# Kernel tuning notes

Measured on AMD Instinct MI355X. Metric: run time of the kernel, lower is better.

Reference implementation:

```python
"""One conditioned hybrid decoder layer: parallel stick-breaking attention and multi-head latent attention branches.

Inputs:
  x          (BATCH, SEQ, D_MODEL) float32 residual stream
  c          (BATCH, D_MODEL) float32 per-sequence conditioning vector
  positions  (BATCH, SEQ) int32 token positions (rotary phase of the MLA branch)
  per-layer parameters stacked on a leading DEPTH axis, final norm gain (D_MODEL,)
Output:
  (BATCH, SEQ, D_MODEL) final-RMSNormed residual stream.

Per layer: h = adaLN(RMSNorm(x), c); one combined input projection of h is split into
stick-breaking q/k/v + SiLU gate, MLA q-latent / kv-latent / shared rotary key + SiLU gate,
and two per-channel sigmoid merge gates. Each branch output is SiLU-gated, projected to
D_MODEL, the two branches are merged by their sigmoid gates, passed through one output
projection and added to the residual through the adaLN gate.
"""
import math
import jax, jax.numpy as jnp
from jax import lax
import numpy as np

D_MODEL = 1024
BATCH = 4
SEQ = 4096
DEPTH = 1

SB_HEADS = 8
SB_HEAD_DIM = 64
SB_WIDTH = SB_HEADS * SB_HEAD_DIM
MLA_HEADS = 8
MLA_NOPE_DIM = 64
MLA_ROPE_DIM = 32
MLA_V_DIM = 64
MLA_Q_RANK = 384
MLA_KV_RANK = 256
MLA_WIDTH = MLA_HEADS * MLA_V_DIM
MLA_QK_DIM = MLA_NOPE_DIM + MLA_ROPE_DIM

Q_BLOCK = 128
ROPE_BASE = 10000.0
EPS = 1e-6

SPLITS = (SB_WIDTH, SB_WIDTH, SB_WIDTH, SB_WIDTH,
          MLA_Q_RANK, MLA_KV_RANK, MLA_ROPE_DIM, MLA_WIDTH,
          D_MODEL, D_MODEL)
IN_WIDTH = int(sum(SPLITS))
SPLIT_POINTS = tuple(int(v) for v in np.cumsum(SPLITS)[:-1])


def rmsnorm(x, g):
    xf = x.astype(jnp.float32)
    y = xf * lax.rsqrt(jnp.mean(xf * xf, axis=-1, keepdims=True) + EPS)
    return (y * g.astype(jnp.float32)).astype(x.dtype)


def rope(x, positions):
    r = x.shape[-1]
    inv_freq = ROPE_BASE ** (-jnp.arange(0, r, 2, dtype=jnp.float32) / r)
    ang = positions.astype(jnp.float32)[:, :, None, None] * inv_freq
    cos, sin = jnp.cos(ang), jnp.sin(ang)
    xf = x.astype(jnp.float32)
    x1, x2 = xf[..., : r // 2], xf[..., r // 2:]
    return jnp.concatenate([x1 * cos - x2 * sin, x1 * sin + x2 * cos], axis=-1)


def to_blocks(t):
    b, h, s, d = t.shape
    return t.reshape(b, h, s // Q_BLOCK, Q_BLOCK, d).transpose(2, 0, 1, 3, 4)


def from_blocks(t):
    n, b, h, q, d = t.shape
    return t.transpose(1, 2, 0, 3, 4).reshape(b, h, n * q, d)


def stick_breaking_attention(q, k, v):
    s_len = k.shape[2]
    scale = 1.0 / math.sqrt(q.shape[-1])
    key_idx = jnp.arange(s_len)

    def block(args):
        qb, i = args
        z = jnp.einsum('bhqd,bhkd->bhqk', qb, k) * scale
        q_idx = i * Q_BLOCK + jnp.arange(Q_BLOCK)
        strict = key_idx[None, :] < q_idx[:, None]
        log_one_minus = jnp.where(strict, jax.nn.log_sigmoid(-z), 0.0)
        suffix = lax.cumsum(log_one_minus, axis=3, reverse=True) - log_one_minus
        w = jnp.where(strict, jnp.exp(jax.nn.log_sigmoid(z) + suffix), 0.0)
        return jnp.einsum('bhqk,bhkd->bhqd', w, v)

    n_blk = s_len // Q_BLOCK
    out = lax.map(block, (to_blocks(q), jnp.arange(n_blk)))
    return from_blocks(out)


def latent_attention(q_nope, q_pe, k_nope, k_pe, v):
    s_len = k_nope.shape[2]
    scale = 1.0 / math.sqrt(MLA_QK_DIM)
    key_idx = jnp.arange(s_len)

    def block(args):
        qn, qp, i = args
        sc = (jnp.einsum('bhqd,bhkd->bhqk', qn, k_nope)
              + jnp.einsum('bhqr,bkr->bhqk', qp, k_pe)) * scale
        q_idx = i * Q_BLOCK + jnp.arange(Q_BLOCK)
        causal = key_idx[None, :] <= q_idx[:, None]
        p = jax.nn.softmax(jnp.where(causal, sc, -jnp.inf), axis=-1)
        return jnp.einsum('bhqk,bhkd->bhqd', p, v)

    n_blk = s_len // Q_BLOCK
    out = lax.map(block, (to_blocks(q_nope), to_blocks(q_pe), jnp.arange(n_blk)))
    return from_blocks(out)


def split_heads(t, h):
    b, s, w = t.shape
    return t.reshape(b, s, h, w // h).transpose(0, 2, 1, 3)


def merge_heads(t):
    b, h, s, d = t.shape
    return t.transpose(0, 2, 1, 3).reshape(b, s, h * d)


def setup_inputs(seed: int = 0) -> dict:
    key = jax.random.key(seed)
    ks = jax.random.split(key, 16)
    f32 = jnp.float32

    def nrm(k, shape, fan_in, mult=1.0):
        return jax.random.normal(k, shape, f32) * (mult * fan_in ** -0.5)

    x = jax.random.normal(ks[0], (BATCH, SEQ, D_MODEL), f32)
    c = jax.random.normal(ks[1], (BATCH, D_MODEL), f32)
    positions = jnp.broadcast_to(jnp.arange(SEQ, dtype=jnp.int32), (BATCH, SEQ))
    w_ada = nrm(ks[2], (DEPTH, D_MODEL, 3 * D_MODEL), D_MODEL, 0.2)
    b_ada = jax.random.normal(ks[3], (DEPTH, 3 * D_MODEL), f32) * 0.02
    norm_gain = 1.0 + 0.02 * jax.random.normal(ks[4], (DEPTH, D_MODEL), f32)
    w_in = nrm(ks[5], (DEPTH, D_MODEL, IN_WIDTH), D_MODEL)
    q_norm_gain = 1.0 + 0.02 * jax.random.normal(ks[6], (DEPTH, MLA_Q_RANK), f32)
    w_uq = nrm(ks[7], (DEPTH, MLA_Q_RANK, MLA_HEADS * MLA_QK_DIM), MLA_Q_RANK)
    kv_norm_gain = 1.0 + 0.02 * jax.random.normal(ks[8], (DEPTH, MLA_KV_RANK), f32)
    w_ukv = nrm(ks[9], (DEPTH, MLA_KV_RANK, MLA_HEADS * (MLA_NOPE_DIM + MLA_V_DIM)), MLA_KV_RANK)
    w_branch_a = nrm(ks[10], (DEPTH, SB_WIDTH, D_MODEL), SB_WIDTH)
    w_branch_b = nrm(ks[11], (DEPTH, MLA_WIDTH, D_MODEL), MLA_WIDTH)
    w_out = nrm(ks[12], (DEPTH, D_MODEL, D_MODEL), D_MODEL)
    final_norm_gain = 1.0 + 0.02 * jax.random.normal(ks[13], (D_MODEL,), f32)
    return {"x": x, "c": c, "positions": positions, "w_ada": w_ada, "b_ada": b_ada,
            "norm_gain": norm_gain, "w_in": w_in, "q_norm_gain": q_norm_gain, "w_uq": w_uq,
            "kv_norm_gain": kv_norm_gain, "w_ukv": w_ukv, "w_branch_a": w_branch_a,
            "w_branch_b": w_branch_b, "w_out": w_out, "final_norm_gain": final_norm_gain}


def reference(x, c, positions, w_ada, b_ada, norm_gain, w_in, q_norm_gain, w_uq,
              kv_norm_gain, w_ukv, w_branch_a, w_branch_b, w_out, final_norm_gain):
    b, s, _ = x.shape
    f32 = jnp.float32
    for l in range(DEPTH):
        mod = c @ w_ada[l] + b_ada[l]
        shift, scale, gate = jnp.split(mod, 3, axis=-1)
        h = rmsnorm(x, norm_gain[l]) * (1.0 + scale[:, None, :]) + shift[:, None, :]

        proj = h @ w_in[l]
        (sb_q, sb_k, sb_v, sb_z, c_q, c_kv, k_rot, mla_z, g_a, g_b) = jnp.split(proj, SPLIT_POINTS, axis=-1)

        o_a = stick_breaking_attention(split_heads(sb_q, SB_HEADS).astype(f32),
                                       split_heads(sb_k, SB_HEADS).astype(f32),
                                       split_heads(sb_v, SB_HEADS).astype(f32))
        o_a = merge_heads(o_a).astype(x.dtype)
        y_a = (o_a * jax.nn.silu(sb_z)) @ w_branch_a[l]

        q = (rmsnorm(c_q, q_norm_gain[l]) @ w_uq[l]).reshape(b, s, MLA_HEADS, MLA_QK_DIM)
        q_nope = q[..., :MLA_NOPE_DIM].astype(f32)
        q_pe = rope(q[..., MLA_NOPE_DIM:], positions)
        kv = (rmsnorm(c_kv, kv_norm_gain[l]) @ w_ukv[l]).reshape(b, s, MLA_HEADS, MLA_NOPE_DIM + MLA_V_DIM)
        k_nope = kv[..., :MLA_NOPE_DIM].astype(f32)
        v_b = kv[..., MLA_NOPE_DIM:].astype(f32)
        k_pe = rope(k_rot[:, :, None, :], positions)[:, :, 0, :]
        o_b = latent_attention(q_nope.transpose(0, 2, 1, 3), q_pe.transpose(0, 2, 1, 3),
                               k_nope.transpose(0, 2, 1, 3), k_pe, v_b.transpose(0, 2, 1, 3))
        o_b = merge_heads(o_b).astype(x.dtype)
        y_b = (o_b * jax.nn.silu(mla_z)) @ w_branch_b[l]

        merged = jax.nn.sigmoid(g_a) * y_a + jax.nn.sigmoid(g_b) * y_b
        x = x + gate[:, None, :] * (merged @ w_out[l])
    return rmsnorm(x, final_norm_gain)
```

## Files before the change

kernel.hip:

```cpp
#include <hip/hip_runtime.h>
#include <hip/hip_cooperative_groups.h>
#include <stdint.h>
#include <stdio.h>
namespace cg = cooperative_groups;
#ifndef PROBE_DUP
#define PROBE_DUP 0
#endif

#define DI __device__ __forceinline__
typedef unsigned short bf16_t;
typedef __attribute__((ext_vector_type(8))) short bf16x8;
typedef __attribute__((ext_vector_type(4))) short s16x4;
typedef __attribute__((ext_vector_type(16))) float f32x16;
typedef __attribute__((ext_vector_type(2))) float f32x2;
typedef __attribute__((ext_vector_type(2))) __bf16 bf16x2v;
typedef __attribute__((ext_vector_type(4))) unsigned u32x4;
typedef __attribute__((ext_vector_type(2))) unsigned u32x2;
#define MFMA(a, b, c) __builtin_amdgcn_mfma_f32_32x32x16_bf16((a), (b), (c), 0, 0, 0)

constexpr int NTOK = 16384, SEQL = 4096, DM = 1024;
constexpr int INW = 5280, INWP = 5376;
constexpr int NTHREADS = 256;
constexpr float LOG2E = 1.4426950408889634f;
constexpr float QS_SCALE = 0.125f * 1.4426950408889634f;
constexpr float QM_SCALE = 1.4426950408889634f / 9.797958971132712f;
constexpr float EPSN = 1e-6f;

constexpr int XCD_BAR_WORDS_C = 3456;
constexpr size_t al256(size_t v) { return (v + 255) & ~(size_t)255; }
constexpr size_t OFF_counter = 0;
constexpr size_t OFF_bar = OFF_counter + al256(256);
constexpr size_t OFF_MOD = OFF_bar + al256(XCD_BAR_WORDS_C * 4);
constexpr size_t OFF_ROPE = OFF_MOD + al256(4 * 3072 * 4 * 4);
constexpr size_t OFF_SSQ = OFF_ROPE + al256((size_t)NTOK * 32 * 4);
constexpr size_t OFF_Hb = OFF_SSQ + al256((size_t)2 * NTOK * 4);
constexpr size_t OFF_Qmla = OFF_Hb + al256((size_t)NTOK * 1024 * 2);
constexpr size_t OFF_WuqT = OFF_Qmla + al256((size_t)NTOK * 768 * 2);
constexpr size_t OFF_WukvT = OFF_WuqT + al256((size_t)768 * 384 * 2);
constexpr size_t OFF_WaT = OFF_WukvT + al256((size_t)1024 * 256 * 2);
constexpr size_t OFF_WbT = OFF_WaT + al256((size_t)1024 * 512 * 2);
constexpr size_t OFF_WoT = OFF_WbT + al256((size_t)1024 * 512 * 2);
constexpr size_t OFF_Qsb = OFF_WoT + al256((size_t)1024 * 1024 * 2);
constexpr size_t OFF_Ksb = OFF_Qsb + al256((size_t)NTOK * 512 * 2);
constexpr size_t OFF_VTsb = OFF_Ksb + al256((size_t)NTOK * 512 * 2);
constexpr size_t OFF_Zsb = OFF_VTsb + al256((size_t)NTOK * 512 * 2);
constexpr size_t OFF_OAg = OFF_Zsb + al256((size_t)NTOK * 512 * 2);
constexpr size_t OFF_OBg = OFF_OAg + al256((size_t)NTOK * 512 * 2);
constexpr size_t OFF_Zmla = OFF_OBg + al256((size_t)NTOK * 512 * 2);
constexpr size_t OFF_KPE = OFF_Zmla + al256((size_t)NTOK * 512 * 2);
constexpr size_t OFF_Knope = OFF_KPE + al256((size_t)NTOK * 32 * 2);
constexpr size_t OFF_VTmla = OFF_Knope + al256((size_t)NTOK * 512 * 2);
constexpr size_t WS_NEED = OFF_VTmla + al256((size_t)NTOK * 512 * 2);
struct Params {
  const float *x, *c; const int* pos;
  const float *w_ada, *b_ada, *norm_gain, *w_in, *q_gain, *w_uq, *kv_gain, *w_ukv, *w_a, *w_b, *w_out, *fgain;
  float* out;
  char* ws;
  DI int* counter() const { return (int*)(ws + OFF_counter); }
  DI unsigned* bar() const { return (unsigned*)(ws + OFF_bar); }
  DI float* MOD() const { return (float*)(ws + OFF_MOD); }
  DI float* ROPE() const { return (float*)(ws + OFF_ROPE); }
  DI float* SSQ() const { return (float*)(ws + OFF_SSQ); }
  DI bf16_t* Hb() const { return (bf16_t*)(ws + OFF_Hb); }
  DI bf16_t* Qmla() const { return (bf16_t*)(ws + OFF_Qmla); }
  DI bf16_t* WuqT() const { return (bf16_t*)(ws + OFF_WuqT); }
  DI bf16_t* WukvT() const { return (bf16_t*)(ws + OFF_WukvT); }
  DI bf16_t* WaT() const { return (bf16_t*)(ws + OFF_WaT); }
  DI bf16_t* WbT() const { return (bf16_t*)(ws + OFF_WbT); }
  DI bf16_t* WoT() const { return (bf16_t*)(ws + OFF_WoT); }
  DI bf16_t* Qsb() const { return (bf16_t*)(ws + OFF_Qsb); }
  DI bf16_t* Ksb() const { return (bf16_t*)(ws + OFF_Ksb); }
  DI bf16_t* VTsb() const { return (bf16_t*)(ws + OFF_VTsb); }
  DI bf16_t* Zsb() const { return (bf16_t*)(ws + OFF_Zsb); }
  DI bf16_t* OAg() const { return (bf16_t*)(ws + OFF_OAg); }
  DI bf16_t* OBg() const { return (bf16_t*)(ws + OFF_OBg); }
  DI bf16_t* Zmla() const { return (bf16_t*)(ws + OFF_Zmla); }
  DI bf16_t* KPE() const { return (bf16_t*)(ws + OFF_KPE); }
  DI bf16_t* Knope() const { return (bf16_t*)(ws + OFF_Knope); }
  DI bf16_t* VTmla() const { return (bf16_t*)(ws + OFF_VTmla); }
  DI bf16_t* MERGED() const { return Hb(); }
  DI bf16_t* WinT() const { return Qmla(); }
  DI bf16_t* CQ() const { return OAg(); }
  DI bf16_t* CKV() const { return OBg(); }
  DI bf16_t* GA() const { return (bf16_t*)out; }
  DI bf16_t* GB() const { return (bf16_t*)out + (size_t)NTOK * 1024; }
};


__device__ const float c_invfreq[16] = {
  1.0f, 0.5623413251903491f, 0.31622776601683794f, 0.1778279410038923f, 0.1f, 0.05623413251903491f, 0.03162277660168379f,
  0.01778279410038923f, 0.01f, 0.005623413251903491f, 0.0031622776601683794f, 0.001778279410038923f, 0.001f,
  0.0005623413251903491f, 0.00031622776601683794f, 0.0001778279410038923f};

DI unsigned pk2(float a, float b) { f32x2 v = {a, b}; bf16x2v r = __builtin_convertvector(v, bf16x2v); return __builtin_bit_cast(unsigned, r); }
DI bf16_t tobf(float a) { return (bf16_t)(pk2(a, 0.f) & 0xffffu); }
DI float bf2f(unsigned short u) { return __uint_as_float(((unsigned)u) << 16); }
DI bf16x8 pack8(float a0, float a1, float a2, float a3, float a4, float a5, float a6, float a7) {
  u32x4 p; p[0] = pk2(a0, a1); p[1] = pk2(a2, a3); p[2] = pk2(a4, a5); p[3] = pk2(a6, a7);
  return __builtin_bit_cast(bf16x8, p);
}
DI int crow(int reg, int h) { return (reg & 3) + 8 * (reg >> 2) + 4 * h; }
DI int opaque_tid() { int t = threadIdx.x; asm volatile("" : "+v"(t)); return t; }
DI float half_max(float v) {
  unsigned u = __float_as_uint(v);
  auto r = __builtin_amdgcn_permlane32_swap(u, u, false, false);
  return fmaxf(__uint_as_float(r[0]), __uint_as_float(r[1]));
}
DI float half_sum(float v) {
  unsigned u = __float_as_uint(v);
  auto r = __builtin_amdgcn_permlane32_swap(u, u, false, false);
  return __uint_as_float(r[0]) + __uint_as_float(r[1]);
}
DI float sigmoidf_fast(float v) { return __builtin_amdgcn_rcpf(1.f + __builtin_amdgcn_exp2f(-v * LOG2E)); }
DI float siluf_fast(float v) { return v * sigmoidf_fast(v); }

#define XB_TMO      128
#define XB_XCNT(j)  (256  + 64 * (j))
#define XB_XSUB(j)  (1280 + 64 * (j))
#define XB_XGEN(j)  (2304 + 64 * (j))
#define XB_TOP      3328
#define XB_TOPGEN   3392
#define XCD_BAR_WORDS 3456
#define XB_SPIN_CAP (1u << 18)
#define LAS __attribute__((address_space(3)))
DI unsigned xb_ld(unsigned* p)              { return __hip_atomic_load(p, __ATOMIC_RELAXED, __HIP_MEMORY_SCOPE_AGENT); }
DI unsigned xb_add(unsigned* p, unsigned v) { return __hip_atomic_fetch_add(p, v, __ATOMIC_RELAXED, __HIP_MEMORY_SCOPE_AGENT); }
DI unsigned xb_xcc_id() { return (unsigned)__builtin_amdgcn_s_getreg((3 << 11) | 20) & 0xFu; }
#define XB_SPIN(cond, bar) do { unsigned _sp = 0; while (cond) { __builtin_amdgcn_s_sleep(1); \
    if ((++_sp & 255u) == 0u) { if (xb_ld(&(bar)[XB_TMO])) break; if (_sp > XB_SPIN_CAP) { atomicAdd(&(bar)[XB_TMO], 1u); break; } } } } while (0)
struct XcdBarrier { unsigned* bar; unsigned x; volatile LAS unsigned* st; };
DI XcdBarrier xcd_barrier_post(unsigned* bar, volatile LAS unsigned* st) {
  XcdBarrier b; b.bar = bar; b.x = xb_xcc_id(); b.st = st;
  if (threadIdx.x == 0) (void)xb_add(&bar[XB_XCNT(b.x)], 1u);
  return b;
}
DI void xcd_barrier_complete(unsigned* bar, unsigned x, unsigned& nloc, unsigned& nx) {
  const unsigned G = gridDim.x * gridDim.y * gridDim.z;
  unsigned sum, cnt, mine, sp = 0u;
  for (;;) {
    sum = 0u; cnt = 0u; mine = 0u;
#pragma unroll
    for (unsigned j = 0; j < 16; ++j) { const unsigned c = xb_ld(&bar[XB_XCNT(j)]); sum += c; cnt += (c > 0u) ? 1u : 0u; mine = (j == x) ? c : mine; }
    if (sum == G) break;
    __builtin_amdgcn_s_sleep(1);
    if ((++sp & 255u) == 0u) { if (xb_ld(&bar[XB_TMO])) break; if (sp > XB_SPIN_CAP) { atomicAdd(&bar[XB_TMO], 1u); break; } }
  }
  nloc = mine > 0u ? mine : 1u; nx = cnt > 0u ? cnt : 1u;
}
DI void xcd_barrier(unsigned* bar_, volatile LAS unsigned* st_) {
  XcdBarrier b; b.bar = bar_; b.st = st_; b.x = 0;
  asm volatile("s_waitcnt vmcnt(0)" ::: "memory");
  __syncthreads();
  if (threadIdx.x == 0) {
    unsigned* bar = b.bar;
    b.x = xb_xcc_id();
    __builtin_amdgcn_s_waitcnt(0);
    unsigned nloc = b.st[0], nx = b.st[1];
    if (nloc == 0u) { xcd_barrier_complete(bar, b.x, nloc, nx); b.st[0] = nloc; b.st[1] = nx; }
    const unsigned old = xb_add(&bar[XB_XSUB(b.x)], 1u);
    const unsigned gen = old / nloc;
    if (old + 1u == (gen + 1u) * nloc) {
      __builtin_amdgcn_fence(__ATOMIC_RELEASE, "agent");
      asm volatile("s_waitcnt vmcnt(0)" ::: "memory");
      const unsigned og = xb_add(&bar[XB_TOP], 1u);
      const unsigned tg = og / nx;
      if (og + 1u == (tg + 1u) * nx) xb_add(&bar[XB_TOPGEN], 1u);
      else XB_SPIN(xb_ld(&bar[XB_TOPGEN]) == tg, bar);
      __builtin_amdgcn_fence(__ATOMIC_ACQUIRE, "agent");
      xb_add(&bar[XB_XGEN(b.x)], 1u);
      asm volatile("s_waitcnt vmcnt(0)" ::: "memory");
    } else {
      XB_SPIN(xb_ld(&bar[XB_XGEN(b.x)]) == gen, bar);
      __builtin_amdgcn_fence(__ATOMIC_ACQUIRE, "agent");
      asm volatile("s_waitcnt vmcnt(0)" ::: "memory");
    }
  }
  __syncthreads();
}

constexpr int GSTR = 72;
constexpr int GBUF = 128 * GSTR;
constexpr int SMEM_BYTES = 4 * GBUF * 2 + 1024;

#ifndef GEMM_GLDS
#define GEMM_GLDS 1
#endif
#if GEMM_GLDS
template <bool ROWSS>
DI void gemm_mainloop(const bf16_t* __restrict__ A, int lda, const bf16_t* __restrict__ B, int ldb, int K,
                      bf16_t* sA_, bf16_t* sB_, f32x16 (&acc)[2][2], float* rs) {
  char* smem = (char*)sA_;
  const int tid = opaque_tid(), lane = tid & 63, w = tid >> 6;
  const int wm = w >> 1, wn = w & 1, r = lane & 31, hh = lane >> 5;
  const int lr = lane >> 3, cp = lane & 7;
  const int cl = cp ^ (((w & 1) << 2) + (lr >> 1));
  const unsigned voA = (unsigned)((w * 8 + lr) * lda + cl * 8) * 2u, voB = (unsigned)((w * 8 + lr) * ldb + cl * 8) * 2u;
  const char* Ab = (const char*)A;
  const char* Bb = (const char*)B;
  const int nk = K >> 6;
  char* sw = smem + __builtin_amdgcn_readfirstlane(w) * 1024;
#define GL_STAGE(buf, ko)                                                                                                \
  { _Pragma("unroll") for (int i_ = 0; i_ < 4; ++i_) {                                                                   \
      __builtin_amdgcn_global_load_lds((const unsigned*)(Ab + (size_t)(i_ * 32 * lda + (ko)) * 2 + voA),                \
                                       (unsigned*)(sw + (buf) * 32768 + i_ * 4096), 16, 0, 0);                          \
      __builtin_amdgcn_global_load_lds((const unsigned*)(Bb + (size_t)(i_ * 32 * ldb + (ko)) * 2 + voB),                \
                                       (unsigned*)(sw + (buf) * 32768 + 16384 + i_ * 4096), 16, 0, 0); } }
  const int t3 = hh ^ ((r >> 1) & 7);
  const int arow = (wm * 64 + r) * 128, brow = 16384 + (wn * 64 + r) * 128;
  const int c0 = ((0 ^ t3) << 4), c1 = ((2 ^ t3) << 4), c2 = ((4 ^ t3) << 4), c3 = ((6 ^ t3) << 4);
#define GL_KK(bufp, cx)                                                                                                  \
  { const bf16x8 a0 = *(const bf16x8*)((bufp) + arow + (cx)), a1 = *(const bf16x8*)((bufp) + arow + 4096 + (cx));        \
    const bf16x8 b0 = *(const bf16x8*)((bufp) + brow + (cx)), b1 = *(const bf16x8*)((bufp) + brow + 4096 + (cx));        \
    acc[0][0] = MFMA(a0, b0, acc[0][0]); acc[0][1] = MFMA(a0, b1, acc[0][1]);                                            \
    acc[1][0] = MFMA(a1, b0, acc[1][0]); acc[1][1] = MFMA(a1, b1, acc[1][1]); }
  GL_STAGE(0, 0)
  asm volatile("s_waitcnt vmcnt(0)" ::: "memory");
  __syncthreads();
  for (int ks = 0; ks < nk; ++ks) {
    const int cur = ks & 1;
    if (ks + 1 < nk) GL_STAGE(cur ^ 1, (ks + 1) * 64)
    const char* bp = smem + cur * 32768;
    GL_KK(bp, c0) GL_KK(bp, c1) GL_KK(bp, c2) GL_KK(bp, c3)
    asm volatile("s_waitcnt vmcnt(0)" ::: "memory");
    __syncthreads();
  }
#undef GL_STAGE
#undef GL_KK
}
#else
template <bool ROWSS>
DI void gemm_mainloop(const bf16_t* __restrict__ A, int lda, const bf16_t* __restrict__ B, int ldb, int K,
                      bf16_t* sA, bf16_t* sB, f32x16 (&acc)[2][2], float* rs) {
  const int tid = threadIdx.x, lane = tid & 63, w = tid >> 6;
  const int wm = w >> 1, wn = w & 1, r = lane & 31, hh = lane >> 5;
  const int lrow = tid >> 3, lch = tid & 7;
  const char* Ab = (const char*)A;
  const char* Bb = (const char*)B;
  const unsigned voA = (unsigned)(lrow * lda + lch * 8) * 2u, voB = (unsigned)(lrow * ldb + lch * 8) * 2u;
  uint4 xa0, xa1, xa2, xa3, xb0, xb1, xb2, xb3, ya0, ya1, ya2, ya3, yb0, yb1, yb2, yb3;
  float ss0 = 0.f, ss1 = 0.f, ss2 = 0.f, ss3 = 0.f;
  const int nk = K >> 6;
#define G_LD1(base, i, ld, ko, vo) (*(const uint4*)((base) + (size_t)((i) * 32 * (ld) + (ko)) * 2 + (vo)))
#define G_LOAD(P, ko)                                                                                                    \
  { P##a0 = G_LD1(Ab, 0, lda, ko, voA); P##a1 = G_LD1(Ab, 1, lda, ko, voA); P##a2 = G_LD1(Ab, 2, lda, ko, voA); P##a3 = G_LD1(Ab, 3, lda, ko, voA); \
    P##b0 = G_LD1(Bb, 0, ldb, ko, voB); P##b1 = G_LD1(Bb, 1, ldb, ko, voB); P##b2 = G_LD1(Bb, 2, ldb, ko, voB); P##b3 = G_LD1(Bb, 3, ldb, ko, voB); }
#define G_SSQ(v, s) { unsigned u_[4] = {v.x, v.y, v.z, v.w}; _Pragma("unroll") for (int j_ = 0; j_ < 4; ++j_) { \
    const float lo_ = __uint_as_float(u_[j_] << 16), hi_ = __uint_as_float(u_[j_] & 0xffff0000u); s += lo_ * lo_ + hi_ * hi_; } }
#define G_WRITE(P, bufo)                                                                                                 \
  { *(uint4*)(sA + (bufo) + woff) = P##a0; *(uint4*)(sA + (bufo) + woff + 32 * GSTR) = P##a1;                            \
    *(uint4*)(sA + (bufo) + woff + 64 * GSTR) = P##a2; *(uint4*)(sA + (bufo) + woff + 96 * GSTR) = P##a3;                \
    *(uint4*)(sB + (bufo) + woff) = P##b0; *(uint4*)(sB + (bufo) + woff + 32 * GSTR) = P##b1;                            \
    *(uint4*)(sB + (bufo) + woff + 64 * GSTR) = P##b2; *(uint4*)(sB + (bufo) + woff + 96 * GSTR) = P##b3;                \
    if (ROWSS) { G_SSQ(P##a0, ss0) G_SSQ(P##a1, ss1) G_SSQ(P##a2, ss2) G_SSQ(P##a3, ss3) } }
#define G_COMPUTE(bufo)                                                                                                  \
  { const bf16_t* cA = sA + (bufo) + (wm * 64 + r) * GSTR + hh * 8;                                                      \
    const bf16_t* cB = sB + (bufo) + (wn * 64 + r) * GSTR + hh * 8;                                                      \
    _Pragma("unroll") for (int kk = 0; kk < 4; ++kk) {                                                                   \
      const bf16x8 a0 = *(const bf16x8*)(cA + kk * 16), a1 = *(const bf16x8*)(cA + 32 * GSTR + kk * 16);                 \
      const bf16x8 b0 = *(const bf16x8*)(cB + kk * 16), b1 = *(const bf16x8*)(cB + 32 * GSTR + kk * 16);                 \
      acc[0][0] = MFMA(a0, b0, acc[0][0]); acc[0][1] = MFMA(a0, b1, acc[0][1]);                                          \
      acc[1][0] = MFMA(a1, b0, acc[1][0]); acc[1][1] = MFMA(a1, b1, acc[1][1]); } }
  const int woff = lrow * GSTR + lch * 8;
  G_LOAD(x, 0)
  G_LOAD(y, 64)
  G_WRITE(x, 0)
  __syncthreads();
  for (int ks = 0; ks < nk; ks += 2) {
    if (ks + 2 < nk) G_LOAD(x, (ks + 2) * 64)
    G_COMPUTE(0)
    G_WRITE(y, GBUF)
    __syncthreads();
    if (ks + 3 < nk) G_LOAD(y, (ks + 3) * 64)
    G_COMPUTE(GBUF)
    if (ks + 2 < nk) G_WRITE(x, 0)
    __syncthreads();
  }
#undef G_LOAD
#undef G_LD1
#undef G_SSQ
#undef G_WRITE
#undef G_COMPUTE
  if (ROWSS) {
    float sv[4] = {ss0, ss1, ss2, ss3};
#pragma unroll
    for (int i = 0; i < 4; ++i) {
      float v = sv[i];
      v += __shfl_xor(v, 1); v += __shfl_xor(v, 2); v += __shfl_xor(v, 4);
      if (lch == 0) rs[lrow + 32 * i] = __builtin_amdgcn_rsqf(v / (float)K + EPSN);
    }
  }
}

#endif

DI void zero_acc(f32x16 (&acc)[2][2]) {
#pragma unroll
  for (int a = 0; a < 2; ++a)
#pragma unroll
    for (int b = 0; b < 2; ++b)
#pragma unroll
      for (int i = 0; i < 16; ++i) acc[a][b][i] = 0.f;
}

constexpr int CSTR = 132;
DI void acc_to_lds(f32x16 (&acc)[2][2], float* sC) {
  const int lane = threadIdx.x & 63, w = threadIdx.x >> 6;
  const int wm = w >> 1, wn = w & 1, r = lane & 31, hh = lane >> 5;
#pragma unroll
  for (int mt = 0; mt < 2; ++mt)
#pragma unroll
    for (int nt = 0; nt < 2; ++nt)
#pragma unroll
      for (int i = 0; i < 16; ++i) sC[(wm * 64 + mt * 32 + crow(i, hh)) * CSTR + wn * 64 + nt * 32 + r] = acc[mt][nt][i];
}
template <class F>
DI void epi_rows(const float* sC, F f) {
  const int tx = opaque_tid();
#pragma unroll
  for (int i = 0; i < 8; ++i) {
    const int c = tx + 256 * i, row = c >> 4, cc = (c & 15) * 8;
    const float4 a = *(const float4*)(sC + row * CSTR + cc), b = *(const float4*)(sC + row * CSTR + cc + 4);
    const float v[8] = {a.x, a.y, a.z, a.w, b.x, b.y, b.z, b.w};
    f(i, row, cc, v);
  }
}
DI void store8(bf16_t* p, const float (&v)[8]) { *(bf16x8*)p = pack8(v[0], v[1], v[2], v[3], v[4], v[5], v[6], v[7]); }
DI void epi_vt(const float* sC, bf16_t* VT, int m0, int head0, int c0, int ncol_log2) {
  const int b = m0 >> 12, s0 = m0 & 4095;
  const int nitems = 16 << ncol_log2;
  for (int c = opaque_tid(); c < nitems; c += 256) {
    const int col = c & ((1 << ncol_log2) - 1), rc = c >> ncol_log2;
    float v[8];
#pragma unroll
    for (int j = 0; j < 8; ++j) v[j] = sC[(rc * 8 + j) * CSTR + c0 + col];
    const int head = head0 + (col >> 6), d = col & 63;
    store8(VT + ((size_t)((b * 8 + head) * 64 + d)) * SEQL + s0 + rc * 8, v);
  }
}
DI void rope8(const float* sC, const float* ROPE, int tok, int row, int cc, float (&v)[8]) {
  const float* pr = sC + row * CSTR + (cc ^ 16);
  const bool upper = (cc & 16) != 0;
  const int f0 = cc & 15;
  const float* tb = ROPE + (size_t)tok * 32;
#pragma unroll
  for (int j = 0; j < 8; ++j) {
    const float o = pr[j], cs = tb[f0 + j], sn = tb[16 + f0 + j];
    v[j] = upper ? (o * sn + v[j] * cs) : (v[j] * cs - o * sn);
  }
}

DI void wconv_unit(const float* __restrict__ src, int Nsrc, int K, bf16_t* __restrict__ dst, const float* __restrict__ gain, int ng, int kg, int mode, float* tile) {
  const int tid = threadIdx.x;
  {
    const int k = tid >> 2, cq = tid & 3;
    const int n = ng * 64 + cq * 16;
    int sc = n;
    if (mode == 1) { sc = (n < 2688) ? n : (n < 5248 ? n + 32 : (n < 5280 ? n - 2560 : -1)); }
    const int kk = kg * 64 + k;
    float4 v[4];
    if (sc >= 0) {
      const float* sp = src + (size_t)kk * Nsrc + sc;
#pragma unroll
      for (int i = 0; i < 4; ++i) v[i] = *(const float4*)(sp + 4 * i);
      if (gain) { const float g = gain[kk];
#pragma unroll
        for (int i = 0; i < 4; ++i) { v[i].x *= g; v[i].y *= g; v[i].z *= g; v[i].w *= g; } }
    } else {
#pragma unroll
      for (int i = 0; i < 4; ++i) v[i] = make_float4(0.f, 0.f, 0.f, 0.f);
    }
    float* tp = tile + k * 65 + cq * 16;
#pragma unroll
    for (int i = 0; i < 4; ++i) { tp[4 * i] = v[i].x; tp[4 * i + 1] = v[i].y; tp[4 * i + 2] = v[i].z; tp[4 * i + 3] = v[i].w; }
  }
  __syncthreads();
  {
    const int n = tid >> 2, kc = tid & 3;
    float o[16];
#pragma unroll
    for (int j = 0; j < 16; ++j) o[j] = tile[(kc * 16 + j) * 65 + n];
    bf16_t* dp = dst + (size_t)(ng * 64 + n) * K + kg * 64 + kc * 16;
    *(bf16x8*)dp = pack8(o[0], o[1], o[2], o[3], o[4], o[5], o[6], o[7]);
    *(bf16x8*)(dp + 8) = pack8(o[8], o[9], o[10], o[11], o[12], o[13], o[14], o[15]);
  }
  __syncthreads();
}

DI void phase_prep(const Params& p, char* smem) {
  const int tid = threadIdx.x;
  if (blockIdx.x == 0 && tid < 16) { p.counter()[tid] = 0; }
  for (int i = blockIdx.x * NTHREADS + tid; i < 2 * NTOK; i += gridDim.x * NTHREADS) p.SSQ()[i] = 0.f;
  constexpr int U_MOD = 96 * 4, U_WIN = 84 * 16, U_WUQ = 12 * 6, U_WUKV = 16 * 4, U_WA = 16 * 8, U_WB = 16 * 8, U_WO = 16 * 16, U_ROPE = 1024;
  constexpr int U_TOTAL = U_MOD + U_ROPE + U_WIN + U_WUQ + U_WUKV + U_WA + U_WB + U_WO;
  float* tile = (float*)smem;
  for (int u = blockIdx.x; u < U_TOTAL; u += gridDim.x) {
    int v = u;
    if (v < U_MOD) {
      const int cg32 = v >> 2, kq = v & 3, n0 = cg32 * 32;
      const int kgp = tid >> 5, col = tid & 31;
      const int kb = kq * 256 + kgp * 32;
      float a0 = 0.f, a1 = 0.f, a2 = 0.f, a3 = 0.f;
      const float* wp = p.w_ada + (size_t)kb * 3072 + n0 + col;
      float wv[32];
#pragma unroll
      for (int kk = 0; kk < 32; ++kk) wv[kk] = wp[(size_t)kk * 3072];
#pragma unroll
      for (int kk = 0; kk < 32; ++kk) {
        a0 += wv[kk] * p.c[kb + kk]; a1 += wv[kk] * p.c[1024 + kb + kk]; a2 += wv[kk] * p.c[2048 + kb + kk]; a3 += wv[kk] * p.c[3072 + kb + kk];
      }
      float* red = (float*)smem;
      red[(kgp * 4 + 0) * 32 + col] = a0; red[(kgp * 4 + 1) * 32 + col] = a1; red[(kgp * 4 + 2) * 32 + col] = a2; red[(kgp * 4 + 3) * 32 + col] = a3;
      __syncthreads();
      if (tid < 128) {
        const int b = tid >> 5, cc = tid & 31;
        float s = (kq == 0) ? p.b_ada[n0 + cc] : 0.f;
#pragma unroll
        for (int g = 0; g < 8; ++g) s += red[(g * 4 + b) * 32 + cc];
        p.MOD()[(size_t)(b * 3072 + n0 + cc) * 4 + kq] = s;
      }
      __syncthreads();
      continue;
    }
    v -= U_MOD;
    if (v < U_WIN) { wconv_unit(p.w_in, INW, 1024, p.WinT(), nullptr, v >> 4, v & 15, 1, tile); continue; }
    v -= U_WIN;
    if (v < U_WUQ) { wconv_unit(p.w_uq, 768, 384, p.WuqT(), p.q_gain, v / 6, v % 6, 0, tile); continue; }
    v -= U_WUQ;
    if (v < U_WUKV) { wconv_unit(p.w_ukv, 1024, 256, p.WukvT(), p.kv_gain, v >> 2, v & 3, 0, tile); continue; }
    v -= U_WUKV;
    if (v < U_WA) { wconv_unit(p.w_a, 1024, 512, p.WaT(), nullptr, v >> 3, v & 7, 0, tile); continue; }
    v -= U_WA;
    if (v < U_WB) { wconv_unit(p.w_b, 1024, 512, p.WbT(), nullptr, v >> 3, v & 7, 0, tile); continue; }
    v -= U_WB;
    if (v < U_WO) { wconv_unit(p.w_out, 1024, 1024, p.WoT(), nullptr, v >> 4, v & 15, 0, tile); continue; }
    v -= U_WO;
    {
      const int idx = v * 256 + tid, tok = idx >> 4, i = idx & 15;
      const float ang = (float)p.pos[tok] * c_invfreq[i];
      double t = (double)ang * 0.15915494309189535;
      t -= rint(t);
      const float tf = (float)t;
      p.ROPE()[(size_t)tok * 32 + i] = __builtin_amdgcn_cosf(tf);
      p.ROPE()[(size_t)tok * 32 + 16 + i] = __builtin_amdgcn_sinf(tf);
    }
  }
}

DI float mod_get(const float* MOD, int b, int n) { const float4 q = *(const float4*)(MOD + (size_t)(b * 3072 + n) * 4); return (q.x + q.y) + (q.z + q.w); }

DI void phase_h(const Params& p, char* smem) {
  const int tid = opaque_tid(), lane = tid & 63, w = tid >> 6;
  float* gs = (float*)smem;
  float* sh = gs + 1024;
  for (int rg = blockIdx.x; rg < NTOK / 32; rg += gridDim.x) {
    const int b = (rg * 32) >> 12;
    __syncthreads();
#pragma unroll
    for (int i = 0; i < 4; ++i) {
      const int k = tid + 256 * i;
      gs[k] = p.norm_gain[k] * (1.f + mod_get(p.MOD(), b, 1024 + k));
      sh[k] = mod_get(p.MOD(), b, k);
    }
    __syncthreads();
#pragma unroll 2
    for (int rr = 0; rr < 8; ++rr) {
      const int row = rg * 32 + w * 8 + rr;
      const float* xr = p.x + (size_t)row * DM;
      float4 v[4];
      float ss = 0.f;
#pragma unroll
      for (int i = 0; i < 2; ++i) {
        const int e = 8 * (lane + 64 * i);
        v[2 * i] = *(const float4*)(xr + e);
        v[2 * i + 1] = *(const float4*)(xr + e + 4);
        ss += v[2 * i].x * v[2 * i].x + v[2 * i].y * v[2 * i].y + v[2 * i].z * v[2 * i].z + v[2 * i].w * v[2 * i].w;
        ss += v[2 * i + 1].x * v[2 * i + 1].x + v[2 * i + 1].y * v[2 * i + 1].y + v[2 * i + 1].z * v[2 * i + 1].z + v[2 * i + 1].w * v[2 * i + 1].w;
      }
#pragma unroll
      for (int o = 32; o >= 1; o >>= 1) ss += __shfl_xor(ss, o);
      const float rn = __builtin_amdgcn_rsqf(ss * (1.f / DM) + EPSN);
#pragma unroll
      for (int i = 0; i < 2; ++i) {
        const int e = 8 * (lane + 64 * i);
        const float4 g0 = *(const float4*)(gs + e), g1 = *(const float4*)(gs + e + 4);
        const float4 s0 = *(const float4*)(sh + e), s1 = *(const float4*)(sh + e + 4);
        *(bf16x8*)(p.Hb() + (size_t)row * DM + e) =
            pack8(v[2 * i].x * rn * g0.x + s0.x, v[2 * i].y * rn * g0.y + s0.y, v[2 * i].z * rn * g0.z + s0.z, v[2 * i].w * rn * g0.w + s0.w,
                  v[2 * i + 1].x * rn * g1.x + s1.x, v[2 * i + 1].y * rn * g1.y + s1.y, v[2 * i + 1].z * rn * g1.z + s1.z, v[2 * i + 1].w * rn * g1.w + s1.w);
      }
    }
  }
  __syncthreads();
}

DI void phase_g1(const Params& p, char* smem, bool do_ssq = true) {
  bf16_t* sA = (bf16_t*)smem;
  bf16_t* sB = sA + 2 * GBUF;
  float* sC = (float*)smem;
  float* rs = (float*)(smem + 4 * GBUF * 2);
  constexpr int NCT = INWP / 128;
  const int ntiles = (NTOK / 128) * NCT;
  const int xq = blockIdx.x & 7, lb = blockIdx.x >> 3, nlb = gridDim.x >> 3;
  const bool xmap = (gridDim.x & 7) == 0;
  for (int t = xmap ? lb : (int)blockIdx.x; t < (xmap ? 16 * NCT : ntiles); t += (xmap ? nlb : (int)gridDim.x)) {
    int rt, ct;
    if (xmap) { const int half = t / (8 * NCT), wv = t % (8 * NCT); ct = wv >> 3; rt = 16 * xq + 8 * half + (wv & 7); }
    else { rt = t / NCT; ct = t % NCT; }
    const int m0 = rt * 128, n0 = ct * 128;
    f32x16 acc[2][2];
    zero_acc(acc);
    gemm_mainloop<false>(p.Hb() + (size_t)m0 * DM, DM, p.WinT() + (size_t)n0 * DM, DM, DM, sA, sB, acc, rs);
    acc_to_lds(acc, sC);
    __syncthreads();
    if (ct < 4) {
      epi_rows(sC, [&](int, int row, int cc, const float (&v)[8]) {
        float o[8];
#pragma unroll
        for (int j = 0; j < 8; ++j) o[j] = v[j] * QS_SCALE;
        store8(p.Qsb() + (size_t)(m0 + row) * 512 + n0 + cc, o); });
    } else if (ct < 8) {
      epi_rows(sC, [&](int, int row, int cc, const float (&v)[8]) { store8(p.Ksb() + (size_t)(m0 + row) * 512 + n0 - 512 + cc, v); });
    } else if (ct < 12) {
      epi_vt(sC, p.VTsb(), m0, (n0 - 1024) >> 6, 0, 7);
    } else if (ct < 16) {
      epi_rows(sC, [&](int, int row, int cc, const float (&v)[8]) {
        float o[8];
#pragma unroll
        for (int j = 0; j < 8; ++j) o[j] = siluf_fast(v[j]);
        store8(p.Zsb() + (size_t)(m0 + row) * 512 + n0 - 1536 + cc, o); });
    } else if (ct < 19) {
      epi_rows(sC, [&](int, int row, int cc, const float (&v)[8]) {
        store8(p.CQ() + (size_t)(m0 + row) * 384 + n0 - 2048 + cc, v);
        float q = 0.f;
#pragma unroll
        for (int j = 0; j < 8; ++j) q += v[j] * v[j];
        q += __shfl_xor(q, 1); q += __shfl_xor(q, 2); q += __shfl_xor(q, 4); q += __shfl_xor(q, 8);
        if (do_ssq && (threadIdx.x & 15) == 0) atomicAdd(p.SSQ() + m0 + row, q); });
    } else if (ct < 21) {
      epi_rows(sC, [&](int, int row, int cc, const float (&v)[8]) {
        store8(p.CKV() + (size_t)(m0 + row) * 256 + n0 - 2432 + cc, v);
        float q = 0.f;
#pragma unroll
        for (int j = 0; j < 8; ++j) q += v[j] * v[j];
        q += __shfl_xor(q, 1); q += __shfl_xor(q, 2); q += __shfl_xor(q, 4); q += __shfl_xor(q, 8);
        if (do_ssq && (threadIdx.x & 15) == 0) atomicAdd(p.SSQ() + NTOK + m0 + row, q); });
    } else if (ct < 25) {
      epi_rows(sC, [&](int, int row, int cc, const float (&v)[8]) {
        float o[8];
#pragma unroll
        for (int j = 0; j < 8; ++j) o[j] = siluf_fast(v[j]);
        store8(p.Zmla() + (size_t)(m0 + row) * 512 + n0 - 2688 + cc, o); });
    } else if (ct < 33) {
      epi_rows(sC, [&](int, int row, int cc, const float (&v)[8]) {
        float o[8];
#pragma unroll
        for (int j = 0; j < 8; ++j) o[j] = sigmoidf_fast(v[j]);
        store8(p.GA() + (size_t)(m0 + row) * 1024 + n0 - 3200 + cc, o); });
    } else if (ct < 41) {
      epi_rows(sC, [&](int, int row, int cc, const float (&v)[8]) {
        float o[8];
#pragma unroll
        for (int j = 0; j < 8; ++j) o[j] = sigmoidf_fast(v[j]);
        store8(p.GB() + (size_t)(m0 + row) * 1024 + n0 - 4224 + cc, o); });
    } else {
      epi_rows(sC, [&](int, int row, int cc, const float (&v)[8]) {
        if (cc < 32) {
          float o[8];
#pragma unroll
          for (int j = 0; j < 8; ++j) o[j] = v[j];
          rope8(sC, p.ROPE(), m0 + row, row, cc, o);
          store8(p.KPE() + (size_t)(m0 + row) * 32 + cc, o);
        } });
    }
    __syncthreads();
  }
}

DI void phase_g2(const Params& p, char* smem) {
  bf16_t* sA = (bf16_t*)smem;
  bf16_t* sB = sA + 2 * GBUF;
  float* sC = (float*)smem;
  float* rs = (float*)(smem + 4 * GBUF * 2);
  constexpr int NQ = 128 * 6, NKV = 128 * 8;
  for (int t = blockIdx.x; t < NQ + NKV; t += gridDim.x) {
    f32x16 acc[2][2];
    zero_acc(acc);
    if (t < NQ) {
      const int rt = t / 6, ct = t % 6, m0 = rt * 128, n0 = ct * 128;
      if (threadIdx.x < 128) rs[threadIdx.x] = __builtin_amdgcn_rsqf(p.SSQ()[m0 + threadIdx.x] * (1.f / 384.f) + EPSN);
      gemm_mainloop<false>(p.CQ() + (size_t)m0 * 384, 384, p.WuqT() + (size_t)n0 * 384, 384, 384, sA, sB, acc, rs);
      acc_to_lds(acc, sC);
      __syncthreads();
      epi_rows(sC, [&](int, int row, int cc, const float (&v)[8]) {
        const int col = n0 + cc;
        float o[8];
#pragma unroll
        for (int j = 0; j < 8; ++j) o[j] = v[j];
        if (((col >> 5) % 3) == 2) rope8(sC, p.ROPE(), m0 + row, row, cc, o);
        const float sc = rs[row] * QM_SCALE;
#pragma unroll
        for (int j = 0; j < 8; ++j) o[j] *= sc;
        store8(p.Qmla() + (size_t)(m0 + row) * 768 + col, o);
      });
    } else {
      const int t2 = t - NQ;
      const int rt = t2 >> 3, head = t2 & 7, m0 = rt * 128, n0 = head * 128;
      if (threadIdx.x < 128) rs[threadIdx.x] = __builtin_amdgcn_rsqf(p.SSQ()[NTOK + m0 + threadIdx.x] * (1.f / 256.f) + EPSN);
      gemm_mainloop<false>(p.CKV() + (size_t)m0 * 256, 256, p.WukvT() + (size_t)n0 * 256, 256, 256, sA, sB, acc, rs);
      acc_to_lds(acc, sC);
      __syncthreads();
      epi_rows(sC, [&](int, int row, int cc, const float (&v)[8]) {
        if (cc < 64) {
          const float sc = rs[row];
          float o[8];
#pragma unroll
          for (int j = 0; j < 8; ++j) o[j] = v[j] * sc;
          store8(p.Knope() + (size_t)(m0 + row) * 512 + head * 64 + cc, o);
        } });
      {
        const int b = m0 >> 12, s0 = m0 & 4095;
        for (int c = opaque_tid(); c < 1024; c += 256) {
          const int col = c & 63, rc = c >> 6;
          float v[8];
#pragma unroll
          for (int j = 0; j < 8; ++j) v[j] = sC[(rc * 8 + j) * CSTR + 64 + col] * rs[rc * 8 + j];
          store8(p.VTmla() + ((size_t)((b * 8 + head) * 64 + col)) * SEQL + s0 + rc * 8, v);
        }
      }
    }
    __syncthreads();
  }
}

constexpr int VSTR = 68;

template <bool MLA>
DI void attn_item(const Params& p, int b, int h, int qb, char* smem) {
  constexpr int DK = MLA ? 96 : 64;
  constexpr int KSTR = MLA ? 104 : 72;
  constexpr int NKS = DK / 16;
  bf16_t* sK = (bf16_t*)smem;
  bf16_t* sV = sK + 2 * 64 * KSTR;
  const int tid = threadIdx.x, lane = tid & 63, w = tid >> 6, r = lane & 31, hh = lane >> 5;
  const int tokb = b * SEQL;
  const int tok0 = tokb + qb * 128;
  const int qw = qb * 128 + w * 32;

  bf16x8 qf[NKS];
  {
    const bf16_t* qptr = MLA ? (p.Qmla() + (size_t)(tok0 + w * 32 + r) * 768 + h * 96 + hh * 8) : (p.Qsb() + (size_t)(tok0 + w * 32 + r) * 512 + h * 64 + hh * 8);
#pragma unroll
    for (int ks = 0; ks < NKS; ++ks) qf[ks] = *(const bf16x8*)(qptr + ks * 16);
  }
  bf16x8 tf[2];
  if (!MLA) {
#pragma unroll
    for (int st = 0; st < 2; ++st)
#pragma unroll
      for (int e = 0; e < 8; ++e) { const int j = 16 * st + 8 * (e >> 2) + 4 * hh + (e & 3); tf[st][e] = (j >= r) ? (short)0x3F80 : (short)0; }
  }

  f32x16 oacc[2];
#pragma unroll
  for (int i = 0; i < 16; ++i) { oacc[0][i] = 0.f; oacc[1][i] = 0.f; }
  float carry = 0.f;
  float mrun = 0.f, lrun = 0.f;

  const bf16_t* Kg = MLA ? p.Knope() : p.Ksb();
  const bf16_t* VTg = (MLA ? p.VTmla() : p.VTsb()) + (size_t)((b * 8 + h) * 64) * SEQL;
  const int nt = 2 * qb + 2;

  uint4 xk0, xk1, xv0, xv1, xp, yk0, yk1, yv0, yv1, yp;
  xp = make_uint4(0, 0, 0, 0); yp = xp;
  const int prow = tid >> 3, pch = tid & 7;
  const bf16_t* kgp = Kg + (size_t)(tokb + prow) * 512 + h * 64 + pch * 8;
  const bf16_t* vgp = VTg + (size_t)prow * SEQL + pch * 8;
  const bf16_t* pgp = p.KPE() + (size_t)(tokb + (tid >> 2)) * 32 + (tid & 3) * 8;
#define ATT_GLOAD(P, kt_)                                                          \
  {                                                                                \
    const int kt__ = (kt_);                                                        \
    P##k0 = *(const uint4*)(kgp + (size_t)(kt__ * 64) * 512);                      \
    P##k1 = *(const uint4*)(kgp + (size_t)(kt__ * 64 + 32) * 512);                 \
    P##v0 = *(const uint4*)(vgp + kt__ * 64);                                      \
    P##v1 = *(const uint4*)(vgp + (size_t)32 * SEQL + kt__ * 64);                  \
    if (MLA) P##p = *(const uint4*)(pgp + (size_t)(kt__ * 64) * 32);               \
  }
#define ATT_SWRITE(P, buf_)                                                        \
  {                                                                                \
    bf16_t* dK = sK + (buf_) * 64 * KSTR;                                          \
    bf16_t* dV = sV + (buf_) * 64 * VSTR;                                          \
    *(uint4*)(dK + prow * KSTR + pch * 8) = P##k0;                                 \
    *(uint4*)(dK + (prow + 32) * KSTR + pch * 8) = P##k1;                          \
    uint2* dv0 = (uint2*)(dV + prow * VSTR + pch * 8);                             \
    dv0[0] = make_uint2(P##v0.x, P##v0.y); dv0[1] = make_uint2(P##v0.z, P##v0.w);  \
    uint2* dv1 = (uint2*)(dV + (prow + 32) * VSTR + pch * 8);                      \
    dv1[0] = make_uint2(P##v1.x, P##v1.y); dv1[1] = make_uint2(P##v1.z, P##v1.w);  \
    if (MLA) *(uint4*)(dK + (tid >> 2) * KSTR + 64 + (tid & 3) * 8) = P##p;        \
  }
#define ATT_KT(i_) (MLA ? (i_) : (nt - 1 - (i_)))

  ATT_GLOAD(x, ATT_KT(0));
  ATT_GLOAD(y, ATT_KT(1));
  ATT_SWRITE(x, 0);
  __syncthreads();
  bool alive = true;
  for (int it0 = 0; alive; it0 += 2) {
#pragma unroll
   for (int half = 0; half < 2; ++half) {
    const int it = it0 + half;
    const int kt = ATT_KT(it);
    const int cur = half;
    const bool more = (it + 1 < nt);
    if (it + 2 < nt) { if (half == 0) ATT_GLOAD(x, ATT_KT(it + 2)) else ATT_GLOAD(y, ATT_KT(it + 2)) }
    const bf16_t* cK = sK + cur * 64 * KSTR;
    const bf16_t* cV = sV + cur * 64 * VSTR;
    if (MLA) {
      if (kt * 64 <= qw + 31) {
        f32x16 s0, s1;
        {
          const float sinit = -mrun;
#pragma unroll
          for (int i = 0; i < 16; ++i) { s0[i] = sinit; s1[i] = sinit; }
        }
        __builtin_amdgcn_s_setprio(1);
#pragma unroll
        for (int ks = 0; ks < NKS; ++ks) {
          const bf16x8 k0 = *(const bf16x8*)(cK + r * KSTR + ks * 16 + hh * 8);
          const bf16x8 k1 = *(const bf16x8*)(cK + (32 + r) * KSTR + ks * 16 + hh * 8);
          s0 = MFMA(k0, qf[ks], s0);
          s1 = MFMA(k1, qf[ks], s1);
        }
        __builtin_amdgcn_s_setprio(0);
        if (kt * 64 + 63 > qw) {
          const int lim = qw + r - kt * 64;
#pragma unroll
          for (int i = 0; i < 16; ++i) { if (crow(i, hh) > lim) s0[i] = -1e30f; if (32 + crow(i, hh) > lim) s1[i] = -1e30f; }
        }
        float m0 = fmaxf(fmaxf(s0[0], s0[1]), s0[2]), m1 = fmaxf(fmaxf(s1[0], s1[1]), s1[2]);
#pragma unroll
        for (int i = 3; i < 15; i += 2) { m0 = fmaxf(fmaxf(m0, s0[i]), s0[i + 1]); m1 = fmaxf(fmaxf(m1, s1[i]), s1[i + 1]); }
        float mloc = fmaxf(fmaxf(m0, s0[15]), fmaxf(m1, s1[15]));
        mloc = half_max(mloc);
        const bool first = (it == 0);
        const float delta = first ? mloc : fmaxf(mloc, 0.f);
        if (first || __builtin_amdgcn_ballot_w64(delta > 0.f) != 0ull) {
          const float alpha = first ? 0.f : __builtin_amdgcn_exp2f(-delta);
          mrun += delta;
          lrun *= alpha;
#pragma unroll
          for (int i = 0; i < 16; ++i) { oacc[0][i] *= alpha; oacc[1][i] *= alpha; s0[i] -= delta; s1[i] -= delta; }
        }
        float ps0 = 0.f, ps1 = 0.f;
#pragma unroll
        for (int i = 0; i < 16; ++i) { s0[i] = __builtin_amdgcn_exp2f(s0[i]); s1[i] = __builtin_amdgcn_exp2f(s1[i]); ps0 += s0[i]; ps1 += s1[i]; }
        lrun += ps0 + ps1;
        bf16x8 pf4[4];
        pf4[0] = pack8(s0[0], s0[1], s0[2], s0[3], s0[4], s0[5], s0[6], s0[7]);
        pf4[1] = pack8(s0[8], s0[9], s0[10], s0[11], s0[12], s0[13], s0[14], s0[15]);
        pf4[2] = pack8(s1[0], s1[1], s1[2], s1[3], s1[4], s1[5], s1[6], s1[7]);
        pf4[3] = pack8(s1[8], s1[9], s1[10], s1[11], s1[12], s1[13], s1[14], s1[15]);
        __builtin_amdgcn_s_setprio(1);
#pragma unroll
        for (int st = 0; st < 4; ++st)
#pragma unroll
          for (int dt = 0; dt < 2; ++dt) {
            const bf16_t* vp = cV + (dt * 32 + r) * VSTR + st * 16 + 4 * hh;
            const s16x4 lo = *(const s16x4*)vp;
            const s16x4 hi = *(const s16x4*)(vp + 8);
            const bf16x8 vf = __builtin_shufflevector(lo, hi, 0, 1, 2, 3, 4, 5, 6, 7);
            oacc[dt] = MFMA(vf, pf4[st], oacc[dt]);
          }
        __builtin_amdgcn_s_setprio(0);
      }
    } else
#pragma unroll
    for (int si = 0; si < 2; ++si) {
      const int sub = MLA ? si : (1 - si);
      const int kb = kt * 64 + sub * 32;
      if (kb > qw) continue;
      const bool diag = (kb == qw);
      f32x16 s;
      {
        const float sinit = MLA ? -mrun : 0.f;
#pragma unroll
        for (int i = 0; i < 16; ++i) s[i] = sinit;
      }
      __builtin_amdgcn_s_setprio(1);
#pragma unroll
      for (int ks = 0; ks < NKS; ++ks) {
        const bf16x8 kf = *(const bf16x8*)(cK + (sub * 32 + r) * KSTR + ks * 16 + hh * 8);
        s = MFMA(kf, qf[ks], s);
      }
      __builtin_amdgcn_s_setprio(0);
      bf16x8 pf[2];
      if (!MLA) {
        float sp[16];
        float tsum = 0.f;
#pragma unroll
        for (int i = 0; i < 16; ++i) {
          const float z = s[i];
          float v = __builtin_amdgcn_logf(1.f + __builtin_amdgcn_exp2f(fminf(z, 126.f)));
          if (diag && !(crow(i, hh) < r)) v = 0.f;
          sp[i] = v;
          tsum += v;
        }
        f32x16 cacc;
#pragma unroll
        for (int i = 0; i < 16; ++i) cacc[i] = carry;
        cacc = MFMA(tf[0], pack8(sp[0], sp[1], sp[2], sp[3], sp[4], sp[5], sp[6], sp[7]), cacc);
        cacc = MFMA(tf[1], pack8(sp[8], sp[9], sp[10], sp[11], sp[12], sp[13], sp[14], sp[15]), cacc);
        float pr[16];
#pragma unroll
        for (int i = 0; i < 16; ++i) {
          float v = __builtin_amdgcn_exp2f(s[i] - cacc[i]);
          if (diag && !(crow(i, hh) < r)) v = 0.f;
          pr[i] = v;
        }
        carry += half_sum(tsum);
        pf[0] = pack8(pr[0], pr[1], pr[2], pr[3], pr[4], pr[5], pr[6], pr[7]);
        pf[1] = pack8(pr[8], pr[9], pr[10], pr[11], pr[12], pr[13], pr[14], pr[15]);
      } else {
        if (diag) {
#pragma unroll
          for (int i = 0; i < 16; ++i) if (!(crow(i, hh) <= r)) s[i] = -1e30f;
        }
        float mloc = fmaxf(fmaxf(s[0], s[1]), s[2]);
#pragma unroll
        for (int i = 3; i < 15; i += 2) mloc = fmaxf(fmaxf(mloc, s[i]), s[i + 1]);
        mloc = fmaxf(mloc, s[15]);
        mloc = half_max(mloc);
        const bool first = (it == 0) && (si == 0);
        const float delta = first ? mloc : fmaxf(mloc, 0.f);
        if (first || __builtin_amdgcn_ballot_w64(delta > 0.f) != 0ull) {
          const float alpha = first ? 0.f : __builtin_amdgcn_exp2f(-delta);
          mrun += delta;
          lrun *= alpha;
#pragma unroll
          for (int i = 0; i < 16; ++i) { oacc[0][i] *= alpha; oacc[1][i] *= alpha; s[i] -= delta; }
        }
        float pr[16];
        float ps0 = 0.f, ps1 = 0.f;
#pragma unroll
        for (int i = 0; i < 16; i += 2) { pr[i] = __builtin_amdgcn_exp2f(s[i]); pr[i + 1] = __builtin_amdgcn_exp2f(s[i + 1]); ps0 += pr[i]; ps1 += pr[i + 1]; }
        lrun += ps0 + ps1;
        pf[0] = pack8(pr[0], pr[1], pr[2], pr[3], pr[4], pr[5], pr[6], pr[7]);
        pf[1] = pack8(pr[8], pr[9], pr[10], pr[11], pr[12], pr[13], pr[14], pr[15]);
      }
      __builtin_amdgcn_s_setprio(1);
#pragma unroll
      for (int dt = 0; dt < 2; ++dt)
#pragma unroll
        for (int st = 0; st < 2; ++st) {
          const bf16_t* vp = cV + (dt * 32 + r) * VSTR + sub * 32 + st * 16 + 4 * hh;
          const s16x4 lo = *(const s16x4*)vp;
          const s16x4 hi = *(const s16x4*)(vp + 8);
          const bf16x8 vf = __builtin_shufflevector(lo, hi, 0, 1, 2, 3, 4, 5, 6, 7);
          oacc[dt] = MFMA(vf, pf[st], oacc[dt]);
        }
      __builtin_amdgcn_s_setprio(0);
    }
    if (more) { if (half == 0) ATT_SWRITE(y, 1) else ATT_SWRITE(x, 0) }
    if (!MLA) {
      int* flg = (int*)(smem + SMEM_BYTES - 64) + (it & 1) * 4;
      const bool wok = (__builtin_amdgcn_ballot_w64(carry >= 160.f) == ~0ull);
      if (lane == 0) flg[w] = wok ? 1 : 0;
      __syncthreads();
      alive = more && ((flg[0] & flg[1] & flg[2] & flg[3]) == 0);
    } else {
      __syncthreads();
      alive = more;
    }
    if (!alive) break;
   }
  }
#undef ATT_GLOAD
#undef ATT_SWRITE
#undef ATT_KT
  float inv = 1.f;
  if (MLA) { const float lt = half_sum(lrun); inv = 1.f / lt; }
  const int tok = tok0 + w * 32 + r;
  const bf16_t* zg = (MLA ? p.Zmla() : p.Zsb()) + (size_t)tok * 512 + h * 64;
  bf16_t* og = (MLA ? p.OBg() : p.OAg()) + (size_t)tok * 512 + h * 64;
#pragma unroll
  for (int dt = 0; dt < 2; ++dt)
#pragma unroll
    for (int g = 0; g < 4; ++g) {
      const int d = dt * 32 + 8 * g + 4 * hh;
      const u32x2 zz = *(const u32x2*)(zg + d);
      const float z0 = __uint_as_float(zz[0] << 16), z1 = __uint_as_float(zz[0] & 0xffff0000u);
      const float z2 = __uint_as_float(zz[1] << 16), z3 = __uint_as_float(zz[1] & 0xffff0000u);
      u32x2 o;
      o[0] = pk2(oacc[dt][4 * g] * inv * z0, oacc[dt][4 * g + 1] * inv * z1);
      o[1] = pk2(oacc[dt][4 * g + 2] * inv * z2, oacc[dt][4 * g + 3] * inv * z3);
      *(u32x2*)(og + d) = o;
    }
}

DI void phase_attn(const Params& p, char* smem, int cbase, int only) {
  int* s_item = (int*)(smem + SMEM_BYTES - 16);
  const int q0 = blockIdx.x & 7;
  int qi = 0;
  for (;;) {
    if (threadIdx.x == 0) {
      int item = -1;
      while (qi < 8) {
        const int q = (q0 + qi) & 7;
        const int idx = atomicAdd(p.counter() + cbase + q, 1);
        if (idx < 256) { item = q * 256 + idx; break; }
        ++qi;
      }
      *s_item = item;
    }
    __syncthreads();
    const int item = *s_item;
    __syncthreads();
    if (item < 0) break;
    const int q = item >> 8, idx = item & 255;
    const int i2 = idx & 127;
    const int bh = q + 8 * (i2 & 3);
    const int qb = 31 - (i2 >> 2);
    if (idx < 128) { if (only != 2) attn_item<true>(p, bh >> 3, bh & 7, qb, smem); }
    else { if (only != 1) attn_item<false>(p, bh >> 3, bh & 7, qb, smem); }
  }
}

DI void phase_g3(const Params& p, char* smem) {
  bf16_t* sA = (bf16_t*)smem;
  bf16_t* sB = sA + 2 * GBUF;
  float* sC = (float*)smem;
  float* rs = (float*)(smem + 4 * GBUF * 2);
  const int xq = blockIdx.x & 7, lb = blockIdx.x >> 3, nlb = gridDim.x >> 3;
  const bool xmap = (gridDim.x & 7) == 0;
  for (int t = xmap ? lb : (int)blockIdx.x; t < (xmap ? 128 : 1024); t += (xmap ? nlb : (int)gridDim.x)) {
    const int rt = xmap ? (16 * xq + 8 * (t >> 6) + (t & 7)) : (t >> 3), ct = xmap ? ((t >> 3) & 7) : (t & 7);
    const int m0 = rt * 128, n0 = ct * 128;
    f32x16 acc[2][2];
    zero_acc(acc);
    gemm_mainloop<false>(p.OAg() + (size_t)m0 * 512, 512, p.WaT() + (size_t)n0 * 512, 512, 512, sA, sB, acc, rs);
    acc_to_lds(acc, sC);
    __syncthreads();
    const int txo = opaque_tid();
#pragma unroll
    for (int i = 0; i < 8; ++i) {
      const int c = txo + 256 * i, row = c >> 4, cc = (c & 15) * 8;
      const u32x4 g = *(const u32x4*)(p.GA() + (size_t)(m0 + row) * 1024 + n0 + cc);
      const float4 a = *(const float4*)(sC + row * CSTR + cc), b = *(const float4*)(sC + row * CSTR + cc + 4);
      u32x4 y;
      y[0] = pk2(a.x * __uint_as_float(g[0] << 16), a.y * __uint_as_float(g[0] & 0xffff0000u));
      y[1] = pk2(a.z * __uint_as_float(g[1] << 16), a.w * __uint_as_float(g[1] & 0xffff0000u));
      y[2] = pk2(b.x * __uint_as_float(g[2] << 16), b.y * __uint_as_float(g[2] & 0xffff0000u));
      y[3] = pk2(b.z * __uint_as_float(g[3] << 16), b.w * __uint_as_float(g[3] & 0xffff0000u));
      *(u32x4*)(p.MERGED() + (size_t)(m0 + row) * 1024 + n0 + cc) = y;
    }
    __syncthreads();
    zero_acc(acc);
    gemm_mainloop<false>(p.OBg() + (size_t)m0 * 512, 512, p.WbT() + (size_t)n0 * 512, 512, 512, sA, sB, acc, rs);
    acc_to_lds(acc, sC);
    __syncthreads();
    const int txo2 = opaque_tid();
#pragma unroll
    for (int i = 0; i < 8; ++i) {
      const int c = txo2 + 256 * i, row = c >> 4, cc = (c & 15) * 8;
      const u32x4 g = *(const u32x4*)(p.GB() + (size_t)(m0 + row) * 1024 + n0 + cc);
      const u32x4 yv = *(const u32x4*)(p.MERGED() + (size_t)(m0 + row) * 1024 + n0 + cc);
      const float4 a = *(const float4*)(sC + row * CSTR + cc), b = *(const float4*)(sC + row * CSTR + cc + 4);
      u32x4 o;
      o[0] = pk2(__uint_as_float(yv[0] << 16) + a.x * __uint_as_float(g[0] << 16), __uint_as_float(yv[0] & 0xffff0000u) + a.y * __uint_as_float(g[0] & 0xffff0000u));
      o[1] = pk2(__uint_as_float(yv[1] << 16) + a.z * __uint_as_float(g[1] << 16), __uint_as_float(yv[1] & 0xffff0000u) + a.w * __uint_as_float(g[1] & 0xffff0000u));
      o[2] = pk2(__uint_as_float(yv[2] << 16) + b.x * __uint_as_float(g[2] << 16), __uint_as_float(yv[2] & 0xffff0000u) + b.y * __uint_as_float(g[2] & 0xffff0000u));
      o[3] = pk2(__uint_as_float(yv[3] << 16) + b.z * __uint_as_float(g[3] << 16), __uint_as_float(yv[3] & 0xffff0000u) + b.w * __uint_as_float(g[3] & 0xffff0000u));
      *(u32x4*)(p.MERGED() + (size_t)(m0 + row) * 1024 + n0 + cc) = o;
    }
    __syncthreads();
  }
}

DI void phase_g4(const Params& p, char* smem) {
  bf16_t* sA = (bf16_t*)smem;
  bf16_t* sB = sA + 2 * GBUF;
  float* sC = (float*)smem;
  float* rs = (float*)(smem + 4 * GBUF * 2);
  const int xq = blockIdx.x & 7, lb = blockIdx.x >> 3, nlb = gridDim.x >> 3;
  const bool xmap = (gridDim.x & 7) == 0;
  for (int t = xmap ? lb : (int)blockIdx.x; t < (xmap ? 128 : 1024); t += (xmap ? nlb : (int)gridDim.x)) {
    const int rt = xmap ? (16 * xq + 8 * (t >> 6) + (t & 7)) : (t >> 3), ct = xmap ? ((t >> 3) & 7) : (t & 7);
    const int m0 = rt * 128, n0 = ct * 128;
    f32x16 acc[2][2];
    zero_acc(acc);
    if (threadIdx.x < 128) rs[threadIdx.x] = mod_get(p.MOD(), m0 >> 12, 2048 + n0 + threadIdx.x);
    gemm_mainloop<false>(p.MERGED() + (size_t)m0 * 1024, 1024, p.WoT() + (size_t)n0 * 1024, 1024, 1024, sA, sB, acc, rs);
    acc_to_lds(acc, sC);
    __syncthreads();
    const int txo = opaque_tid();
#pragma unroll
    for (int i = 0; i < 8; ++i) {
      const int c = txo + 256 * i, row = c >> 4, cc = (c & 15) * 8;
      const size_t go = (size_t)(m0 + row) * 1024 + n0 + cc;
      const float4 x0 = *(const float4*)(p.x + go), x1 = *(const float4*)(p.x + go + 4);
      const float4 a = *(const float4*)(sC + row * CSTR + cc), b = *(const float4*)(sC + row * CSTR + cc + 4);
      const float4 g0 = *(const float4*)(rs + cc), g1 = *(const float4*)(rs + cc + 4);
      float4 o0, o1;
      o0.x = x0.x + g0.x * a.x; o0.y = x0.y + g0.y * a.y; o0.z = x0.z + g0.z * a.z; o0.w = x0.w + g0.w * a.w;
      o1.x = x1.x + g1.x * b.x; o1.y = x1.y + g1.y * b.y; o1.z = x1.z + g1.z * b.z; o1.w = x1.w + g1.w * b.w;
      *(float4*)(p.out + go) = o0;
      *(float4*)(p.out + go + 4) = o1;
    }
    __syncthreads();
  }
}

DI void phase_final(const Params& p) {
  const int lane = threadIdx.x & 63, w = threadIdx.x >> 6;
  const int gw = blockIdx.x * 4 + w, nw = gridDim.x * 4;
  for (int row = gw; row < NTOK; row += nw) {
    float* xr = p.out + (size_t)row * DM;
    float4 v[4];
    float ss = 0.f;
#pragma unroll
    for (int i = 0; i < 4; ++i) {
      v[i] = *(const float4*)(xr + 4 * (lane + 64 * i));
      ss += v[i].x * v[i].x + v[i].y * v[i].y + v[i].z * v[i].z + v[i].w * v[i].w;
    }
#pragma unroll
    for (int o = 32; o >= 1; o >>= 1) ss += __shfl_xor(ss, o);
    const float rn = __builtin_amdgcn_rsqf(ss * (1.f / DM) + EPSN);
#pragma unroll
    for (int i = 0; i < 4; ++i) {
      const int e = 4 * (lane + 64 * i);
      const float4 g = *(const float4*)(p.fgain + e);
      float4 o;
      o.x = v[i].x * rn * g.x; o.y = v[i].y * rn * g.y; o.z = v[i].z * rn * g.z; o.w = v[i].w * rn * g.w;
      *(float4*)(xr + e) = o;
    }
  }
}

template <int PH>
__global__ void __launch_bounds__(NTHREADS, 2) mega_kernel(Params p) {
  __shared__ __attribute__((aligned(16))) char smem[SMEM_BYTES];
  if (PH < 0) {
    if (p.ws == nullptr) cg::this_grid().sync();
    volatile LAS unsigned* xst = (volatile LAS unsigned*)(smem + SMEM_BYTES - 32);
    if (threadIdx.x == 0) { xst[0] = 0u; xst[1] = 0u; }
    __syncthreads();
    (void)xcd_barrier_post(p.bar(), xst);
    phase_prep(p, smem); xcd_barrier(p.bar(), (volatile LAS unsigned*)(smem + SMEM_BYTES - 32));
#if PROBE_DUP == 4
    phase_prep(p, smem); xcd_barrier(p.bar(), (volatile LAS unsigned*)(smem + SMEM_BYTES - 32));
#endif
    phase_h(p, smem); xcd_barrier(p.bar(), (volatile LAS unsigned*)(smem + SMEM_BYTES - 32));
#if PROBE_DUP == 5
    phase_h(p, smem); xcd_barrier(p.bar(), (volatile LAS unsigned*)(smem + SMEM_BYTES - 32));
#endif
    phase_g1(p, smem); xcd_barrier(p.bar(), (volatile LAS unsigned*)(smem + SMEM_BYTES - 32));
#if PROBE_DUP == 1
    phase_g1(p, smem, false); xcd_barrier(p.bar(), (volatile LAS unsigned*)(smem + SMEM_BYTES - 32));
#endif
    phase_g2(p, smem); xcd_barrier(p.bar(), (volatile LAS unsigned*)(smem + SMEM_BYTES - 32));
#if PROBE_DUP == 8
    phase_g2(p, smem); xcd_barrier(p.bar(), (volatile LAS unsigned*)(smem + SMEM_BYTES - 32));
#endif
    phase_attn(p, smem, 0, 0); xcd_barrier(p.bar(), (volatile LAS unsigned*)(smem + SMEM_BYTES - 32));
#if PROBE_DUP == 2
    phase_attn(p, smem, 8, 1); xcd_barrier(p.bar(), (volatile LAS unsigned*)(smem + SMEM_BYTES - 32));
#endif
#if PROBE_DUP == 3
    phase_attn(p, smem, 8, 2); xcd_barrier(p.bar(), (volatile LAS unsigned*)(smem + SMEM_BYTES - 32));
#endif
    phase_g3(p, smem); xcd_barrier(p.bar(), (volatile LAS unsigned*)(smem + SMEM_BYTES - 32));
#if PROBE_DUP == 6
    phase_g3(p, smem); xcd_barrier(p.bar(), (volatile LAS unsigned*)(smem + SMEM_BYTES - 32));
#endif
    phase_g4(p, smem); xcd_barrier(p.bar(), (volatile LAS unsigned*)(smem + SMEM_BYTES - 32));
#if PROBE_DUP == 7
    phase_g4(p, smem); xcd_barrier(p.bar(), (volatile LAS unsigned*)(smem + SMEM_BYTES - 32));
#endif
    phase_final(p);
  } else {
    if (PH == 0) phase_prep(p, smem);
    if (PH == 1) phase_h(p, smem);
    if (PH == 2) phase_g1(p, smem);
    if (PH == 3) phase_g2(p, smem);
    if (PH == 4) phase_attn(p, smem, 0, 0);
    if (PH == 5) phase_g3(p, smem);
    if (PH == 6) phase_g4(p, smem);
    if (PH == 7) phase_final(p);
  }
}

#ifndef PROBE_DUP
#define PROBE_DUP 0
#endif
#ifndef MK_SPLIT
#define MK_SPLIT 0
#endif

extern "C" void kernel_launch(void* const* d_in, const int* in_sizes, int n_in, void* d_out, int out_size, void* d_ws, size_t ws_size, hipStream_t stream) {
  Params p{};
  p.x = (const float*)d_in[0]; p.c = (const float*)d_in[1]; p.pos = (const int*)d_in[2];
  p.w_ada = (const float*)d_in[3]; p.b_ada = (const float*)d_in[4]; p.norm_gain = (const float*)d_in[5];
  p.w_in = (const float*)d_in[6]; p.q_gain = (const float*)d_in[7]; p.w_uq = (const float*)d_in[8];
  p.kv_gain = (const float*)d_in[9]; p.w_ukv = (const float*)d_in[10]; p.w_a = (const float*)d_in[11];
  p.w_b = (const float*)d_in[12]; p.w_out = (const float*)d_in[13]; p.fgain = (const float*)d_in[14];
  p.out = (float*)d_out;
  p.ws = (char*)d_ws;
  if (WS_NEED > ws_size) { fprintf(stderr, "workspace too small: need %zu have %zu\n", (size_t)WS_NEED, ws_size); return; }

  static int grid_blocks = 0;
  if (!grid_blocks) {
    int dev = 0, cus = 0, per_cu = 0;
    hipGetDevice(&dev);
    hipDeviceGetAttribute(&cus, hipDeviceAttributeMultiprocessorCount, dev);
    hipOccupancyMaxActiveBlocksPerMultiprocessor(&per_cu, mega_kernel<-1>, NTHREADS, 0);
    if (per_cu > 2) per_cu = 2;
    if (per_cu < 1) per_cu = 1;
    grid_blocks = cus * per_cu;
  }
#if MK_SPLIT
  mega_kernel<0><<<grid_blocks, NTHREADS, 0, stream>>>(p);
  mega_kernel<1><<<grid_blocks, NTHREADS, 0, stream>>>(p);
  mega_kernel<2><<<grid_blocks, NTHREADS, 0, stream>>>(p);
  mega_kernel<3><<<grid_blocks, NTHREADS, 0, stream>>>(p);
  mega_kernel<4><<<grid_blocks, NTHREADS, 0, stream>>>(p);
  mega_kernel<5><<<grid_blocks, NTHREADS, 0, stream>>>(p);
  mega_kernel<6><<<grid_blocks, NTHREADS, 0, stream>>>(p);
  mega_kernel<7><<<grid_blocks, NTHREADS, 0, stream>>>(p);
#else
  hipMemsetAsync((char*)d_ws + OFF_bar, 0, XCD_BAR_WORDS * 4, stream);
  void* args[] = {&p};
  hipError_t e = hipLaunchCooperativeKernel((void*)mega_kernel<-1>, dim3(grid_blocks), dim3(NTHREADS), args, 0, stream);
  if (e != hipSuccess) fprintf(stderr, "cooperative launch failed: %s (grid %d)\n", hipGetErrorString(e), grid_blocks);
#endif
}
```

Baseline: 721.5 us.

## Switch GEMM phases to 256x256 tiles with 512-thread blocks and 16x16x32 MFMA

Replaces the 128x128 double-buffered GEMM mainloop with a 256x256 tile per block: 8 waves, four LDS stage buffers and a hand-scheduled ping-pong pipeline of global_load_lds staging, priority-boosted 16x16x32 MFMAs and explicit barriers. Block size doubles to 512 threads at one block per CU, and the prep, epilogue and final-norm phases are adapted to the new thread count. The aim is more operand reuse per byte loaded and better overlap of loads with MFMA. The cost is much larger LDS use and four epilogue passes per tile through LDS, and the other phases now run at lower block-level occupancy.

```diff
diff --git a/kernel.hip b/kernel.hip
--- a/kernel.hip
+++ b/kernel.hip
@@ -16,11 +16,12 @@
 typedef __attribute__((ext_vector_type(2))) __bf16 bf16x2v;
 typedef __attribute__((ext_vector_type(4))) unsigned u32x4;
 typedef __attribute__((ext_vector_type(2))) unsigned u32x2;
+typedef __attribute__((ext_vector_type(4))) float f32x4;
 #define MFMA(a, b, c) __builtin_amdgcn_mfma_f32_32x32x16_bf16((a), (b), (c), 0, 0, 0)
 
 constexpr int NTOK = 16384, SEQL = 4096, DM = 1024;
 constexpr int INW = 5280, INWP = 5376;
-constexpr int NTHREADS = 256;
+constexpr int NTHREADS = 512;
 constexpr float LOG2E = 1.4426950408889634f;
 constexpr float QS_SCALE = 0.125f * 1.4426950408889634f;
 constexpr float QM_SCALE = 1.4426950408889634f / 9.797958971132712f;
@@ -180,145 +181,117 @@
 
 constexpr int GSTR = 72;
 constexpr int GBUF = 128 * GSTR;
-constexpr int SMEM_BYTES = 4 * GBUF * 2 + 1024;
-
-#ifndef GEMM_GLDS
-#define GEMM_GLDS 1
-#endif
-#if GEMM_GLDS
-template <bool ROWSS>
-DI void gemm_mainloop(const bf16_t* __restrict__ A, int lda, const bf16_t* __restrict__ B, int ldb, int K,
-                      bf16_t* sA_, bf16_t* sB_, f32x16 (&acc)[2][2], float* rs) {
-  char* smem = (char*)sA_;
-  const int tid = opaque_tid(), lane = tid & 63, w = tid >> 6;
-  const int wm = w >> 1, wn = w & 1, r = lane & 31, hh = lane >> 5;
-  const int lr = lane >> 3, cp = lane & 7;
-  const int cl = cp ^ (((w & 1) << 2) + (lr >> 1));
-  const unsigned voA = (unsigned)((w * 8 + lr) * lda + cl * 8) * 2u, voB = (unsigned)((w * 8 + lr) * ldb + cl * 8) * 2u;
-  const char* Ab = (const char*)A;
-  const char* Bb = (const char*)B;
-  const int nk = K >> 6;
-  char* sw = smem + __builtin_amdgcn_readfirstlane(w) * 1024;
-#define GL_STAGE(buf, ko)                                                                                                \
-  { _Pragma("unroll") for (int i_ = 0; i_ < 4; ++i_) {                                                                   \
-      __builtin_amdgcn_global_load_lds((const unsigned*)(Ab + (size_t)(i_ * 32 * lda + (ko)) * 2 + voA),                \
-                                       (unsigned*)(sw + (buf) * 32768 + i_ * 4096), 16, 0, 0);                          \
-      __builtin_amdgcn_global_load_lds((const unsigned*)(Bb + (size_t)(i_ * 32 * ldb + (ko)) * 2 + voB),                \
-                                       (unsigned*)(sw + (buf) * 32768 + 16384 + i_ * 4096), 16, 0, 0); } }
-  const int t3 = hh ^ ((r >> 1) & 7);
-  const int arow = (wm * 64 + r) * 128, brow = 16384 + (wn * 64 + r) * 128;
-  const int c0 = ((0 ^ t3) << 4), c1 = ((2 ^ t3) << 4), c2 = ((4 ^ t3) << 4), c3 = ((6 ^ t3) << 4);
-#define GL_KK(bufp, cx)                                                                                                  \
-  { const bf16x8 a0 = *(const bf16x8*)((bufp) + arow + (cx)), a1 = *(const bf16x8*)((bufp) + arow + 4096 + (cx));        \
-    const bf16x8 b0 = *(const bf16x8*)((bufp) + brow + (cx)), b1 = *(const bf16x8*)((bufp) + brow + 4096 + (cx));        \
-    acc[0][0] = MFMA(a0, b0, acc[0][0]); acc[0][1] = MFMA(a0, b1, acc[0][1]);                                            \
-    acc[1][0] = MFMA(a1, b0, acc[1][0]); acc[1][1] = MFMA(a1, b1, acc[1][1]); }
-  GL_STAGE(0, 0)
-  asm volatile("s_waitcnt vmcnt(0)" ::: "memory");
-  __syncthreads();
-  for (int ks = 0; ks < nk; ++ks) {
-    const int cur = ks & 1;
-    if (ks + 1 < nk) GL_STAGE(cur ^ 1, (ks + 1) * 64)
-    const char* bp = smem + cur * 32768;
-    GL_KK(bp, c0) GL_KK(bp, c1) GL_KK(bp, c2) GL_KK(bp, c3)
-    asm volatile("s_waitcnt vmcnt(0)" ::: "memory");
-    __syncthreads();
-  }
-#undef GL_STAGE
-#undef GL_KK
-}
-#else
-template <bool ROWSS>
-DI void gemm_mainloop(const bf16_t* __restrict__ A, int lda, const bf16_t* __restrict__ B, int ldb, int K,
-                      bf16_t* sA, bf16_t* sB, f32x16 (&acc)[2][2], float* rs) {
-  const int tid = threadIdx.x, lane = tid & 63, w = tid >> 6;
-  const int wm = w >> 1, wn = w & 1, r = lane & 31, hh = lane >> 5;
-  const int lrow = tid >> 3, lch = tid & 7;
-  const char* Ab = (const char*)A;
-  const char* Bb = (const char*)B;
-  const unsigned voA = (unsigned)(lrow * lda + lch * 8) * 2u, voB = (unsigned)(lrow * ldb + lch * 8) * 2u;
-  uint4 xa0, xa1, xa2, xa3, xb0, xb1, xb2, xb3, ya0, ya1, ya2, ya3, yb0, yb1, yb2, yb3;
-  float ss0 = 0.f, ss1 = 0.f, ss2 = 0.f, ss3 = 0.f;
-  const int nk = K >> 6;
-#define G_LD1(base, i, ld, ko, vo) (*(const uint4*)((base) + (size_t)((i) * 32 * (ld) + (ko)) * 2 + (vo)))
-#define G_LOAD(P, ko)                                                                                                    \
-  { P##a0 = G_LD1(Ab, 0, lda, ko, voA); P##a1 = G_LD1(Ab, 1, lda, ko, voA); P##a2 = G_LD1(Ab, 2, lda, ko, voA); P##a3 = G_LD1(Ab, 3, lda, ko, voA); \
-    P##b0 = G_LD1(Bb, 0, ldb, ko, voB); P##b1 = G_LD1(Bb, 1, ldb, ko, voB); P##b2 = G_LD1(Bb, 2, ldb, ko, voB); P##b3 = G_LD1(Bb, 3, ldb, ko, voB); }
-#define G_SSQ(v, s) { unsigned u_[4] = {v.x, v.y, v.z, v.w}; _Pragma("unroll") for (int j_ = 0; j_ < 4; ++j_) { \
-    const float lo_ = __uint_as_float(u_[j_] << 16), hi_ = __uint_as_float(u_[j_] & 0xffff0000u); s += lo_ * lo_ + hi_ * hi_; } }
-#define G_WRITE(P, bufo)                                                                                                 \
-  { *(uint4*)(sA + (bufo) + woff) = P##a0; *(uint4*)(sA + (bufo) + woff + 32 * GSTR) = P##a1;                            \
-    *(uint4*)(sA + (bufo) + woff + 64 * GSTR) = P##a2; *(uint4*)(sA + (bufo) + woff + 96 * GSTR) = P##a3;                \
-    *(uint4*)(sB + (bufo) + woff) = P##b0; *(uint4*)(sB + (bufo) + woff + 32 * GSTR) = P##b1;                            \
-    *(uint4*)(sB + (bufo) + woff + 64 * GSTR) = P##b2; *(uint4*)(sB + (bufo) + woff + 96 * GSTR) = P##b3;                \
-    if (ROWSS) { G_SSQ(P##a0, ss0) G_SSQ(P##a1, ss1) G_SSQ(P##a2, ss2) G_SSQ(P##a3, ss3) } }
-#define G_COMPUTE(bufo)                                                                                                  \
-  { const bf16_t* cA = sA + (bufo) + (wm * 64 + r) * GSTR + hh * 8;                                                      \
-    const bf16_t* cB = sB + (bufo) + (wn * 64 + r) * GSTR + hh * 8;                                                      \
-    _Pragma("unroll") for (int kk = 0; kk < 4; ++kk) {                                                                   \
-      const bf16x8 a0 = *(const bf16x8*)(cA + kk * 16), a1 = *(const bf16x8*)(cA + 32 * GSTR + kk * 16);                 \
-      const bf16x8 b0 = *(const bf16x8*)(cB + kk * 16), b1 = *(const bf16x8*)(cB + 32 * GSTR + kk * 16);                 \
-      acc[0][0] = MFMA(a0, b0, acc[0][0]); acc[0][1] = MFMA(a0, b1, acc[0][1]);                                          \
-      acc[1][0] = MFMA(a1, b0, acc[1][0]); acc[1][1] = MFMA(a1, b1, acc[1][1]); } }
-  const int woff = lrow * GSTR + lch * 8;
-  G_LOAD(x, 0)
-  G_LOAD(y, 64)
-  G_WRITE(x, 0)
-  __syncthreads();
-  for (int ks = 0; ks < nk; ks += 2) {
-    if (ks + 2 < nk) G_LOAD(x, (ks + 2) * 64)
-    G_COMPUTE(0)
-    G_WRITE(y, GBUF)
-    __syncthreads();
-    if (ks + 3 < nk) G_LOAD(y, (ks + 3) * 64)
-    G_COMPUTE(GBUF)
-    if (ks + 2 < nk) G_WRITE(x, 0)
-    __syncthreads();
-  }
-#undef G_LOAD
-#undef G_LD1
-#undef G_SSQ
-#undef G_WRITE
-#undef G_COMPUTE
-  if (ROWSS) {
-    float sv[4] = {ss0, ss1, ss2, ss3};
-#pragma unroll
-    for (int i = 0; i < 4; ++i) {
-      float v = sv[i];
-      v += __shfl_xor(v, 1); v += __shfl_xor(v, 2); v += __shfl_xor(v, 4);
-      if (lch == 0) rs[lrow + 32 * i] = __builtin_amdgcn_rsqf(v / (float)K + EPSN);
-    }
-  }
-}
-
-#endif
-
-DI void zero_acc(f32x16 (&acc)[2][2]) {
+constexpr int SMEM_BYTES = 131072 + 4096;
+
+constexpr int G8_HT = 128 * 64;
+DI int lds_byte(int r, int c) { const int st = (r >> 4) * 2 + (c >> 5), rr = r & 15, cc = c & 31, ob = rr * 64 + cc * 2; return st * 1024 + (ob ^ (((ob >> 9) & 1) << 5)); }
+DI void stage_rc(int b, int& R, int& C) { const int st = b / 1024, sb = b % 1024, swz = sb ^ (((sb >> 9) & 1) << 5); R = (st >> 1) * 16 + swz / 64; C = (st & 1) * 32 + (swz % 64) / 2; }
+
+DI void gemm8_tile(const bf16_t* __restrict__ A, const bf16_t* __restrict__ Bt, const int K, bf16_t* shm, f32x4 (&acc)[2][2][4][2]) {
+  const int tid = opaque_tid();
+  const int wid = tid >> 6, lane = tid & 63, wr = wid >> 2, wc = wid & 3, fr = lane & 15, fq = lane >> 4;
+  const int swz = (fr * 64 + fq * 16) ^ ((fr >> 3) << 5);
+  const char* aRd = (const char*)shm + swz + wr * 8192;
+  const char* bRd = (const char*)shm + 65536 + swz + wc * 4096;
+  int sr0, sc0, sr1, sc1;
+  stage_rc(tid * 16, sr0, sc0);
+  stage_rc(tid * 16 + 8192, sr1, sc1);
+  const unsigned so0 = (unsigned)(sr0 * K + sc0) * 2u, so1 = (unsigned)(sr1 * K + sc1) * 2u;
+  char* const stw = (char*)shm + __builtin_amdgcn_readfirstlane(tid & ~63) * 16;
+  const char* const Ab = (const char*)A;
+  const char* const Bb = (const char*)Bt;
+#define SA(b, h) (((b) * 2 + (h)) * 16384)
+#define SB(b, h) ((4 + (b) * 2 + (h)) * 16384)
+#define STAGE(P, BASE, br, kt) do { const char* g_ = (BASE) + ((long)(br) * K + (long)(kt) * 64) * 2;                        \
+    __builtin_amdgcn_global_load_lds((const unsigned*)(g_ + so0), (unsigned*)(stw + (P)), 16, 0, 0);                          \
+    __builtin_amdgcn_global_load_lds((const unsigned*)(g_ + so1), (unsigned*)(stw + (P) + 8192), 16, 0, 0); } while (0)
+#define LDA(dst, b, h) _Pragma("unroll") for (int m = 0; m < 4; ++m) _Pragma("unroll") for (int k = 0; k < 2; ++k) \
+    dst[m][k] = *reinterpret_cast<const bf16x8*>(aRd + ((b) * 2 + (h)) * 16384 + (m * 2 + k) * 1024)
+#define LDB(dst, b, h) _Pragma("unroll") for (int n = 0; n < 2; ++n) _Pragma("unroll") for (int k = 0; k < 2; ++k) \
+    dst[n][k] = *reinterpret_cast<const bf16x8*>(bRd + ((b) * 2 + (h)) * 16384 + (n * 2 + k) * 1024)
+#define MMA(ai, bj, At_, Bt_) do { __builtin_amdgcn_s_setprio(1);                                                          \
+    _Pragma("unroll") for (int m = 0; m < 4; ++m) _Pragma("unroll") for (int n = 0; n < 2; ++n) _Pragma("unroll") for (int k = 0; k < 2; ++k) \
+      acc[ai][bj][m][n] = __builtin_amdgcn_mfma_f32_16x16x32_bf16(At_[m][k], Bt_[n][k], acc[ai][bj][m][n], 0, 0, 0);       \
+    __builtin_amdgcn_s_setprio(0); } while (0)
+#define WAIT_V(n) asm volatile("s_waitcnt vmcnt(" #n ")" ::: "memory")
+#define WAIT_L(n) asm volatile("s_waitcnt lgkmcnt(" #n ")" ::: "memory")
+#define BAR __builtin_amdgcn_s_barrier()
+#define SCHED __builtin_amdgcn_sched_barrier(0)
+  bf16x8 At[4][2], B0[2][2], B1[2][2];
+  const int nt = K / 64;
+  WAIT_V(0);
+  STAGE(SB(0, 0), Bb, 0, 0); STAGE(SA(0, 0), Ab, 0, 0);
+  STAGE(SB(0, 1), Bb, 128, 0); STAGE(SA(0, 1), Ab, 128, 0);
+  if (wr == 1) BAR;
+  WAIT_V(4); BAR;
+  STAGE(SB(1, 0), Bb, 0, 1); STAGE(SA(1, 0), Ab, 0, 1); STAGE(SB(1, 1), Bb, 128, 1);
+  WAIT_V(6); BAR;
+  for (int t = 0; t < nt - 2; t += 2) {
+    LDB(B0, 0, 0); SCHED; LDA(At, 0, 0); STAGE(SA(1, 1), Ab, 128, t + 1);
+    WAIT_L(8); BAR; WAIT_L(0); MMA(0, 0, At, B0); BAR; SCHED;
+    LDB(B1, 0, 1); STAGE(SB(0, 0), Bb, 0, t + 2);
+    BAR; WAIT_L(0); MMA(0, 1, At, B1); BAR;
+    LDA(At, 0, 1); STAGE(SA(0, 0), Ab, 0, t + 2);
+    BAR; WAIT_L(0); MMA(1, 0, At, B0); BAR; SCHED;
+    STAGE(SB(0, 1), Bb, 128, t + 2);
+    WAIT_V(6); BAR; MMA(1, 1, At, B1); BAR;
+    LDB(B0, 1, 0); SCHED; LDA(At, 1, 0); STAGE(SA(0, 1), Ab, 128, t + 2);
+    WAIT_L(8); BAR; WAIT_L(0); MMA(0, 0, At, B0); BAR; SCHED;
+    LDB(B1, 1, 1); STAGE(SB(1, 0), Bb, 0, t + 3);
+    BAR; WAIT_L(0); MMA(0, 1, At, B1); BAR;
+    LDA(At, 1, 1); STAGE(SA(1, 0), Ab, 0, t + 3);
+    BAR; WAIT_L(0); MMA(1, 0, At, B0); BAR; SCHED;
+    STAGE(SB(1, 1), Bb, 128, t + 3);
+    WAIT_V(6); BAR; MMA(1, 1, At, B1); BAR;
+  }
+  { LDB(B0, 0, 0); LDA(At, 0, 0); STAGE(SA(1, 1), Ab, 128, nt - 1);
+    BAR; WAIT_L(0); MMA(0, 0, At, B0); BAR;
+    LDB(B1, 0, 1); BAR; WAIT_L(0); MMA(0, 1, At, B1); BAR;
+    LDA(At, 0, 1); WAIT_V(4); BAR; WAIT_L(0); MMA(1, 0, At, B0); MMA(1, 1, At, B1); BAR; }
+  { LDB(B0, 1, 0); LDA(At, 1, 0); WAIT_V(2); BAR; WAIT_L(0); MMA(0, 0, At, B0); BAR;
+    LDB(B1, 1, 1); WAIT_V(0); BAR; WAIT_L(0); MMA(0, 1, At, B1); BAR;
+    LDA(At, 1, 1); BAR; WAIT_L(0); MMA(1, 0, At, B0); MMA(1, 1, At, B1); BAR; }
+  if (wr == 0) BAR;
+#undef SA
+#undef SB
+#undef STAGE
+#undef LDA
+#undef LDB
+#undef MMA
+#undef WAIT_V
+#undef WAIT_L
+#undef BAR
+#undef SCHED
+}
+
+
+DI void zero_acc8(f32x4 (&acc)[2][2][4][2]) {
 #pragma unroll
   for (int a = 0; a < 2; ++a)
 #pragma unroll
     for (int b = 0; b < 2; ++b)
 #pragma unroll
-      for (int i = 0; i < 16; ++i) acc[a][b][i] = 0.f;
+      for (int m = 0; m < 4; ++m)
+#pragma unroll
+        for (int n = 0; n < 2; ++n) acc[a][b][m][n] = f32x4{0.f, 0.f, 0.f, 0.f};
 }
 
 constexpr int CSTR = 132;
-DI void acc_to_lds(f32x16 (&acc)[2][2], float* sC) {
-  const int lane = threadIdx.x & 63, w = threadIdx.x >> 6;
-  const int wm = w >> 1, wn = w & 1, r = lane & 31, hh = lane >> 5;
-#pragma unroll
-  for (int mt = 0; mt < 2; ++mt)
-#pragma unroll
-    for (int nt = 0; nt < 2; ++nt)
-#pragma unroll
-      for (int i = 0; i < 16; ++i) sC[(wm * 64 + mt * 32 + crow(i, hh)) * CSTR + wn * 64 + nt * 32 + r] = acc[mt][nt][i];
+DI void accq_to_lds(const f32x4 (&q)[4][2], float* sC) {
+  const int tid = opaque_tid(), wid = tid >> 6, lane = tid & 63, wr = wid >> 2, wc = wid & 3, fr = lane & 15, fq = lane >> 4;
+#pragma unroll
+  for (int m = 0; m < 4; ++m)
+#pragma unroll
+    for (int n = 0; n < 2; ++n)
+#pragma unroll
+      for (int j = 0; j < 4; ++j) sC[(wr * 64 + m * 16 + fq * 4 + j) * CSTR + wc * 32 + n * 16 + fr] = q[m][n][j];
 }
 template <class F>
 DI void epi_rows(const float* sC, F f) {
   const int tx = opaque_tid();
 #pragma unroll
-  for (int i = 0; i < 8; ++i) {
-    const int c = tx + 256 * i, row = c >> 4, cc = (c & 15) * 8;
+  for (int i = 0; i < 4; ++i) {
+    const int c = tx + 512 * i, row = c >> 4, cc = (c & 15) * 8;
     const float4 a = *(const float4*)(sC + row * CSTR + cc), b = *(const float4*)(sC + row * CSTR + cc + 4);
     const float v[8] = {a.x, a.y, a.z, a.w, b.x, b.y, b.z, b.w};
     f(i, row, cc, v);
@@ -328,7 +301,7 @@
 DI void epi_vt(const float* sC, bf16_t* VT, int m0, int head0, int c0, int ncol_log2) {
   const int b = m0 >> 12, s0 = m0 & 4095;
   const int nitems = 16 << ncol_log2;
-  for (int c = opaque_tid(); c < nitems; c += 256) {
+  for (int c = opaque_tid(); c < nitems; c += 512) {
     const int col = c & ((1 << ncol_log2) - 1), rc = c >> ncol_log2;
     float v[8];
 #pragma unroll
@@ -349,8 +322,7 @@
   }
 }
 
-DI void wconv_unit(const float* __restrict__ src, int Nsrc, int K, bf16_t* __restrict__ dst, const float* __restrict__ gain, int ng, int kg, int mode, float* tile) {
-  const int tid = threadIdx.x;
+DI void wconv_unit(const float* __restrict__ src, int Nsrc, int K, bf16_t* __restrict__ dst, const float* __restrict__ gain, int ng, int kg, int mode, float* tile, const int tid) {
   {
     const int k = tid >> 2, cq = tid & 3;
     const int n = ng * 64 + cq * 16;
@@ -387,14 +359,14 @@
 }
 
 DI void phase_prep(const Params& p, char* smem) {
-  const int tid = threadIdx.x;
-  if (blockIdx.x == 0 && tid < 16) { p.counter()[tid] = 0; }
-  for (int i = blockIdx.x * NTHREADS + tid; i < 2 * NTOK; i += gridDim.x * NTHREADS) p.SSQ()[i] = 0.f;
+  if (blockIdx.x == 0 && threadIdx.x < 16) { p.counter()[threadIdx.x] = 0; }
+  for (int i = blockIdx.x * NTHREADS + threadIdx.x; i < 2 * NTOK; i += gridDim.x * NTHREADS) p.SSQ()[i] = 0.f;
+  const int half = threadIdx.x >> 8, tid = threadIdx.x & 255;
   constexpr int U_MOD = 96 * 4, U_WIN = 84 * 16, U_WUQ = 12 * 6, U_WUKV = 16 * 4, U_WA = 16 * 8, U_WB = 16 * 8, U_WO = 16 * 16, U_ROPE = 1024;
   constexpr int U_TOTAL = U_MOD + U_ROPE + U_WIN + U_WUQ + U_WUKV + U_WA + U_WB + U_WO;
-  float* tile = (float*)smem;
-  for (int u = blockIdx.x; u < U_TOTAL; u += gridDim.x) {
-    int v = u;
+  float* tile = (float*)smem + half * (64 * 65 + 64);
+  for (int up = blockIdx.x; up < U_TOTAL / 2; up += gridDim.x) {
+    int v = 2 * up + half;
     if (v < U_MOD) {
       const int cg32 = v >> 2, kq = v & 3, n0 = cg32 * 32;
       const int kgp = tid >> 5, col = tid & 31;
@@ -408,7 +380,7 @@
       for (int kk = 0; kk < 32; ++kk) {
         a0 += wv[kk] * p.c[kb + kk]; a1 += wv[kk] * p.c[1024 + kb + kk]; a2 += wv[kk] * p.c[2048 + kb + kk]; a3 += wv[kk] * p.c[3072 + kb + kk];
       }
-      float* red = (float*)smem;
+      float* red = (float*)smem + half * 1024;
       red[(kgp * 4 + 0) * 32 + col] = a0; red[(kgp * 4 + 1) * 32 + col] = a1; red[(kgp * 4 + 2) * 32 + col] = a2; red[(kgp * 4 + 3) * 32 + col] = a3;
       __syncthreads();
       if (tid < 128) {
@@ -422,17 +394,17 @@
       continue;
     }
     v -= U_MOD;
-    if (v < U_WIN) { wconv_unit(p.w_in, INW, 1024, p.WinT(), nullptr, v >> 4, v & 15, 1, tile); continue; }
+    if (v < U_WIN) { wconv_unit(p.w_in, INW, 1024, p.WinT(), nullptr, v >> 4, v & 15, 1, tile, tid); continue; }
     v -= U_WIN;
-    if (v < U_WUQ) { wconv_unit(p.w_uq, 768, 384, p.WuqT(), p.q_gain, v / 6, v % 6, 0, tile); continue; }
+    if (v < U_WUQ) { wconv_unit(p.w_uq, 768, 384, p.WuqT(), p.q_gain, v / 6, v % 6, 0, tile, tid); continue; }
     v -= U_WUQ;
-    if (v < U_WUKV) { wconv_unit(p.w_ukv, 1024, 256, p.WukvT(), p.kv_gain, v >> 2, v & 3, 0, tile); continue; }
+    if (v < U_WUKV) { wconv_unit(p.w_ukv, 1024, 256, p.WukvT(), p.kv_gain, v >> 2, v & 3, 0, tile, tid); continue; }
     v -= U_WUKV;
-    if (v < U_WA) { wconv_unit(p.w_a, 1024, 512, p.WaT(), nullptr, v >> 3, v & 7, 0, tile); continue; }
+    if (v < U_WA) { wconv_unit(p.w_a, 1024, 512, p.WaT(), nullptr, v >> 3, v & 7, 0, tile, tid); continue; }
     v -= U_WA;
-    if (v < U_WB) { wconv_unit(p.w_b, 1024, 512, p.WbT(), nullptr, v >> 3, v & 7, 0, tile); continue; }
+    if (v < U_WB) { wconv_unit(p.w_b, 1024, 512, p.WbT(), nullptr, v >> 3, v & 7, 0, tile, tid); continue; }
     v -= U_WB;
-    if (v < U_WO) { wconv_unit(p.w_out, 1024, 1024, p.WoT(), nullptr, v >> 4, v & 15, 0, tile); continue; }
+    if (v < U_WO) { wconv_unit(p.w_out, 1024, 1024, p.WoT(), nullptr, v >> 4, v & 15, 0, tile, tid); continue; }
     v -= U_WO;
     {
       const int idx = v * 256 + tid, tok = idx >> 4, i = idx & 15;
@@ -452,19 +424,22 @@
   const int tid = opaque_tid(), lane = tid & 63, w = tid >> 6;
   float* gs = (float*)smem;
   float* sh = gs + 1024;
-  for (int rg = blockIdx.x; rg < NTOK / 32; rg += gridDim.x) {
-    const int b = (rg * 32) >> 12;
+  const int xq = blockIdx.x & 7, lb = blockIdx.x >> 3, nlb = gridDim.x >> 3;
+  const bool xmap = (gridDim.x & 7) == 0;
+  for (int rgi = xmap ? lb : (int)blockIdx.x; rgi < (xmap ? 32 : NTOK / 64); rgi += (xmap ? nlb : (int)gridDim.x)) {
+    const int rg = xmap ? (32 * xq + rgi) : rgi;
+    const int b = (rg * 64) >> 12;
     __syncthreads();
 #pragma unroll
-    for (int i = 0; i < 4; ++i) {
-      const int k = tid + 256 * i;
+    for (int i = 0; i < 2; ++i) {
+      const int k = tid + 512 * i;
       gs[k] = p.norm_gain[k] * (1.f + mod_get(p.MOD(), b, 1024 + k));
       sh[k] = mod_get(p.MOD(), b, k);
     }
     __syncthreads();
 #pragma unroll 2
     for (int rr = 0; rr < 8; ++rr) {
-      const int row = rg * 32 + w * 8 + rr;
+      const int row = rg * 64 + w * 8 + rr;
       const float* xr = p.x + (size_t)row * DM;
       float4 v[4];
       float ss = 0.f;
@@ -493,25 +468,7 @@
   __syncthreads();
 }
 
-DI void phase_g1(const Params& p, char* smem, bool do_ssq = true) {
-  bf16_t* sA = (bf16_t*)smem;
-  bf16_t* sB = sA + 2 * GBUF;
-  float* sC = (float*)smem;
-  float* rs = (float*)(smem + 4 * GBUF * 2);
-  constexpr int NCT = INWP / 128;
-  const int ntiles = (NTOK / 128) * NCT;
-  const int xq = blockIdx.x & 7, lb = blockIdx.x >> 3, nlb = gridDim.x >> 3;
-  const bool xmap = (gridDim.x & 7) == 0;
-  for (int t = xmap ? lb : (int)blockIdx.x; t < (xmap ? 16 * NCT : ntiles); t += (xmap ? nlb : (int)gridDim.x)) {
-    int rt, ct;
-    if (xmap) { const int half = t / (8 * NCT), wv = t % (8 * NCT); ct = wv >> 3; rt = 16 * xq + 8 * half + (wv & 7); }
-    else { rt = t / NCT; ct = t % NCT; }
-    const int m0 = rt * 128, n0 = ct * 128;
-    f32x16 acc[2][2];
-    zero_acc(acc);
-    gemm_mainloop<false>(p.Hb() + (size_t)m0 * DM, DM, p.WinT() + (size_t)n0 * DM, DM, DM, sA, sB, acc, rs);
-    acc_to_lds(acc, sC);
-    __syncthreads();
+DI void g1_epi(const Params& p, const float* sC, const int m0, const int n0, const int ct, const bool do_ssq) {
     if (ct < 4) {
       epi_rows(sC, [&](int, int row, int cc, const float (&v)[8]) {
         float o[8];
@@ -572,61 +529,103 @@
           store8(p.KPE() + (size_t)(m0 + row) * 32 + cc, o);
         } });
     }
+}
+
+DI void phase_g1(const Params& p, char* smem, bool do_ssq = true) {
+  bf16_t* shm = (bf16_t*)smem;
+  float* sC = (float*)smem;
+  constexpr int NCT = INWP / 256;
+  const int xq = blockIdx.x & 7, lb = blockIdx.x >> 3, nlb = gridDim.x >> 3;
+  const bool xmap = (gridDim.x & 7) == 0;
+  for (int t = xmap ? lb : (int)blockIdx.x; t < (xmap ? 8 * NCT : 64 * NCT); t += (xmap ? nlb : (int)gridDim.x)) {
+    int rt, ct2;
+    if (xmap) { ct2 = t >> 3; rt = 8 * xq + (t & 7); } else { rt = t / NCT; ct2 = t % NCT; }
+    const int m0 = rt * 256, n0 = ct2 * 256;
+    f32x4 acc[2][2][4][2];
+    zero_acc8(acc);
+    gemm8_tile(p.Hb() + (size_t)m0 * DM, p.WinT() + (size_t)n0 * DM, DM, shm, acc);
+#pragma unroll
+    for (int ai = 0; ai < 2; ++ai)
+#pragma unroll
+      for (int bj = 0; bj < 2; ++bj) {
+        __syncthreads();
+        accq_to_lds(acc[ai][bj], sC);
+        __syncthreads();
+        g1_epi(p, sC, m0 + ai * 128, n0 + bj * 128, ct2 * 2 + bj, do_ssq);
+      }
     __syncthreads();
   }
 }
 
+DI void g2_epi_q(const Params& p, const float* sC, const float* rsq, const int m0, const int n0) {
+  epi_rows(sC, [&](int, int row, int cc, const float (&v)[8]) {
+    const int col = n0 + cc;
+    float o[8];
+#pragma unroll
+    for (int j = 0; j < 8; ++j) o[j] = v[j];
+    if (((col >> 5) % 3) == 2) rope8(sC, p.ROPE(), m0 + row, row, cc, o);
+    const float sc = rsq[row] * QM_SCALE;
+#pragma unroll
+    for (int j = 0; j < 8; ++j) o[j] *= sc;
+    store8(p.Qmla() + (size_t)(m0 + row) * 768 + col, o);
+  });
+}
+DI void g2_epi_kv(const Params& p, const float* sC, const float* rsq, const int m0, const int head) {
+  epi_rows(sC, [&](int, int row, int cc, const float (&v)[8]) {
+    if (cc < 64) {
+      const float sc = rsq[row];
+      float o[8];
+#pragma unroll
+      for (int j = 0; j < 8; ++j) o[j] = v[j] * sc;
+      store8(p.Knope() + (size_t)(m0 + row) * 512 + head * 64 + cc, o);
+    } });
+  const int b = m0 >> 12, s0 = m0 & 4095;
+  for (int c = opaque_tid(); c < 1024; c += 512) {
+    const int col = c & 63, rc = c >> 6;
+    float v[8];
+#pragma unroll
+    for (int j = 0; j < 8; ++j) v[j] = sC[(rc * 8 + j) * CSTR + 64 + col] * rsq[rc * 8 + j];
+    store8(p.VTmla() + ((size_t)((b * 8 + head) * 64 + col)) * SEQL + s0 + rc * 8, v);
+  }
+}
+
 DI void phase_g2(const Params& p, char* smem) {
-  bf16_t* sA = (bf16_t*)smem;
-  bf16_t* sB = sA + 2 * GBUF;
+  bf16_t* shm = (bf16_t*)smem;
   float* sC = (float*)smem;
-  float* rs = (float*)(smem + 4 * GBUF * 2);
-  constexpr int NQ = 128 * 6, NKV = 128 * 8;
-  for (int t = blockIdx.x; t < NQ + NKV; t += gridDim.x) {
-    f32x16 acc[2][2];
-    zero_acc(acc);
-    if (t < NQ) {
-      const int rt = t / 6, ct = t % 6, m0 = rt * 128, n0 = ct * 128;
-      if (threadIdx.x < 128) rs[threadIdx.x] = __builtin_amdgcn_rsqf(p.SSQ()[m0 + threadIdx.x] * (1.f / 384.f) + EPSN);
-      gemm_mainloop<false>(p.CQ() + (size_t)m0 * 384, 384, p.WuqT() + (size_t)n0 * 384, 384, 384, sA, sB, acc, rs);
-      acc_to_lds(acc, sC);
-      __syncthreads();
-      epi_rows(sC, [&](int, int row, int cc, const float (&v)[8]) {
-        const int col = n0 + cc;
-        float o[8];
-#pragma unroll
-        for (int j = 0; j < 8; ++j) o[j] = v[j];
-        if (((col >> 5) % 3) == 2) rope8(sC, p.ROPE(), m0 + row, row, cc, o);
-        const float sc = rs[row] * QM_SCALE;
-#pragma unroll
-        for (int j = 0; j < 8; ++j) o[j] *= sc;
-        store8(p.Qmla() + (size_t)(m0 + row) * 768 + col, o);
-      });
+  float* rs = (float*)(smem + 131072);
+  const int xq = blockIdx.x & 7, lb = blockIdx.x >> 3, nlb = gridDim.x >> 3;
+  const bool xmap = (gridDim.x & 7) == 0;
+  for (int tt = xmap ? lb : (int)blockIdx.x; tt < (xmap ? 56 : 448); tt += (xmap ? nlb : (int)gridDim.x)) {
+    bool isq; int rt, ct;
+    if (xmap) { isq = tt < 24; const int v2 = isq ? tt : tt - 24; rt = 8 * xq + (v2 & 7); ct = v2 >> 3; }
+    else { isq = tt < 192; const int v2 = isq ? tt : tt - 192; rt = isq ? v2 / 3 : v2 >> 2; ct = isq ? v2 % 3 : v2 & 3; }
+    const int m0 = rt * 256, n0 = ct * 256;
+    f32x4 acc[2][2][4][2];
+    zero_acc8(acc);
+    if (isq) {
+      if (threadIdx.x < 256) rs[threadIdx.x] = __builtin_amdgcn_rsqf(p.SSQ()[m0 + threadIdx.x] * (1.f / 384.f) + EPSN);
+      gemm8_tile(p.CQ() + (size_t)m0 * 384, p.WuqT() + (size_t)n0 * 384, 384, shm, acc);
+#pragma unroll
+      for (int ai = 0; ai < 2; ++ai)
+#pragma unroll
+        for (int bj = 0; bj < 2; ++bj) {
+          __syncthreads();
+          accq_to_lds(acc[ai][bj], sC);
+          __syncthreads();
+          g2_epi_q(p, sC, rs + ai * 128, m0 + ai * 128, n0 + bj * 128);
+        }
     } else {
-      const int t2 = t - NQ;
-      const int rt = t2 >> 3, head = t2 & 7, m0 = rt * 128, n0 = head * 128;
-      if (threadIdx.x < 128) rs[threadIdx.x] = __builtin_amdgcn_rsqf(p.SSQ()[NTOK + m0 + threadIdx.x] * (1.f / 256.f) + EPSN);
-      gemm_mainloop<false>(p.CKV() + (size_t)m0 * 256, 256, p.WukvT() + (size_t)n0 * 256, 256, 256, sA, sB, acc, rs);
-      acc_to_lds(acc, sC);
-      __syncthreads();
-      epi_rows(sC, [&](int, int row, int cc, const float (&v)[8]) {
-        if (cc < 64) {
-          const float sc = rs[row];
-          float o[8];
-#pragma unroll
-          for (int j = 0; j < 8; ++j) o[j] = v[j] * sc;
-          store8(p.Knope() + (size_t)(m0 + row) * 512 + head * 64 + cc, o);
-        } });
-      {
-        const int b = m0 >> 12, s0 = m0 & 4095;
-        for (int c = opaque_tid(); c < 1024; c += 256) {
-          const int col = c & 63, rc = c >> 6;
-          float v[8];
-#pragma unroll
-          for (int j = 0; j < 8; ++j) v[j] = sC[(rc * 8 + j) * CSTR + 64 + col] * rs[rc * 8 + j];
-          store8(p.VTmla() + ((size_t)((b * 8 + head) * 64 + col)) * SEQL + s0 + rc * 8, v);
+      if (threadIdx.x < 256) rs[threadIdx.x] = __builtin_amdgcn_rsqf(p.SSQ()[NTOK + m0 + threadIdx.x] * (1.f / 256.f) + EPSN);
+      gemm8_tile(p.CKV() + (size_t)m0 * 256, p.WukvT() + (size_t)n0 * 256, 256, shm, acc);
+#pragma unroll
+      for (int ai = 0; ai < 2; ++ai)
+#pragma unroll
+        for (int bj = 0; bj < 2; ++bj) {
+          __syncthreads();
+          accq_to_lds(acc[ai][bj], sC);
+          __syncthreads();
+          g2_epi_kv(p, sC, rs + ai * 128, m0 + ai * 128, ct * 2 + bj);
         }
-      }
     }
     __syncthreads();
   }
@@ -643,8 +642,8 @@
   bf16_t* sV = sK + 2 * 64 * KSTR;
   const int tid = threadIdx.x, lane = tid & 63, w = tid >> 6, r = lane & 31, hh = lane >> 5;
   const int tokb = b * SEQL;
-  const int tok0 = tokb + qb * 128;
-  const int qw = qb * 128 + w * 32;
+  const int tok0 = tokb + qb * 256;
+  const int qw = qb * 256 + w * 32;
 
   bf16x8 qf[NKS];
   {
@@ -668,34 +667,29 @@
 
   const bf16_t* Kg = MLA ? p.Knope() : p.Ksb();
   const bf16_t* VTg = (MLA ? p.VTmla() : p.VTsb()) + (size_t)((b * 8 + h) * 64) * SEQL;
-  const int nt = 2 * qb + 2;
-
-  uint4 xk0, xk1, xv0, xv1, xp, yk0, yk1, yv0, yv1, yp;
+  const int nt = 4 * qb + 4;
+
+  uint4 xk0, xv0, xp, yk0, yv0, yp;
   xp = make_uint4(0, 0, 0, 0); yp = xp;
   const int prow = tid >> 3, pch = tid & 7;
   const bf16_t* kgp = Kg + (size_t)(tokb + prow) * 512 + h * 64 + pch * 8;
   const bf16_t* vgp = VTg + (size_t)prow * SEQL + pch * 8;
-  const bf16_t* pgp = p.KPE() + (size_t)(tokb + (tid >> 2)) * 32 + (tid & 3) * 8;
+  const bf16_t* pgp = p.KPE() + (size_t)(tokb + ((tid & 255) >> 2)) * 32 + (tid & 3) * 8;
 #define ATT_GLOAD(P, kt_)                                                          \
   {                                                                                \
     const int kt__ = (kt_);                                                        \
     P##k0 = *(const uint4*)(kgp + (size_t)(kt__ * 64) * 512);                      \
-    P##k1 = *(const uint4*)(kgp + (size_t)(kt__ * 64 + 32) * 512);                 \
     P##v0 = *(const uint4*)(vgp + kt__ * 64);                                      \
-    P##v1 = *(const uint4*)(vgp + (size_t)32 * SEQL + kt__ * 64);                  \
-    if (MLA) P##p = *(const uint4*)(pgp + (size_t)(kt__ * 64) * 32);               \
+    if (MLA && tid < 256) P##p = *(const uint4*)(pgp + (size_t)(kt__ * 64) * 32);  \
   }
 #define ATT_SWRITE(P, buf_)                                                        \
   {                                                                                \
     bf16_t* dK = sK + (buf_) * 64 * KSTR;                                          \
     bf16_t* dV = sV + (buf_) * 64 * VSTR;                                          \
     *(uint4*)(dK + prow * KSTR + pch * 8) = P##k0;                                 \
-    *(uint4*)(dK + (prow + 32) * KSTR + pch * 8) = P##k1;                          \
     uint2* dv0 = (uint2*)(dV + prow * VSTR + pch * 8);                             \
     dv0[0] = make_uint2(P##v0.x, P##v0.y); dv0[1] = make_uint2(P##v0.z, P##v0.w);  \
-    uint2* dv1 = (uint2*)(dV + (prow + 32) * VSTR + pch * 8);                      \
-    dv1[0] = make_uint2(P##v1.x, P##v1.y); dv1[1] = make_uint2(P##v1.z, P##v1.w);  \
-    if (MLA) *(uint4*)(dK + (tid >> 2) * KSTR + 64 + (tid & 3) * 8) = P##p;        \
+    if (MLA && tid < 256) *(uint4*)(dK + (tid >> 2) * KSTR + 64 + (tid & 3) * 8) = P##p; \
   }
 #define ATT_KT(i_) (MLA ? (i_) : (nt - 1 - (i_)))
 
@@ -861,11 +855,11 @@
     }
     if (more) { if (half == 0) ATT_SWRITE(y, 1) else ATT_SWRITE(x, 0) }
     if (!MLA) {
-      int* flg = (int*)(smem + SMEM_BYTES - 64) + (it & 1) * 4;
+      int* flg = (int*)(smem + SMEM_BYTES - 128) + (it & 1) * 8;
       const bool wok = (__builtin_amdgcn_ballot_w64(carry >= 160.f) == ~0ull);
       if (lane == 0) flg[w] = wok ? 1 : 0;
       __syncthreads();
-      alive = more && ((flg[0] & flg[1] & flg[2] & flg[3]) == 0);
+      alive = more && ((flg[0] & flg[1] & flg[2] & flg[3] & flg[4] & flg[5] & flg[6] & flg[7]) == 0);
     } else {
       __syncthreads();
       alive = more;
@@ -906,7 +900,7 @@
       while (qi < 8) {
         const int q = (q0 + qi) & 7;
         const int idx = atomicAdd(p.counter() + cbase + q, 1);
-        if (idx < 256) { item = q * 256 + idx; break; }
+        if (idx < 128) { item = q * 256 + idx; break; }
         ++qi;
       }
       *s_item = item;
@@ -916,102 +910,126 @@
     __syncthreads();
     if (item < 0) break;
     const int q = item >> 8, idx = item & 255;
-    const int i2 = idx & 127;
+    const int i2 = idx & 63;
     const int bh = q + 8 * (i2 & 3);
-    const int qb = 31 - (i2 >> 2);
-    if (idx < 128) { if (only != 2) attn_item<true>(p, bh >> 3, bh & 7, qb, smem); }
+    const int qb = 15 - (i2 >> 2);
+    if (idx < 64) { if (only != 2) attn_item<true>(p, bh >> 3, bh & 7, qb, smem); }
     else { if (only != 1) attn_item<false>(p, bh >> 3, bh & 7, qb, smem); }
   }
 }
 
+DI void g3_epi_a(const Params& p, const float* sC, const int m0, const int n0) {
+  const int txo = opaque_tid();
+#pragma unroll
+  for (int i = 0; i < 4; ++i) {
+    const int c = txo + 512 * i, row = c >> 4, cc = (c & 15) * 8;
+    const u32x4 g = *(const u32x4*)(p.GA() + (size_t)(m0 + row) * 1024 + n0 + cc);
+    const float4 a = *(const float4*)(sC + row * CSTR + cc), b = *(const float4*)(sC + row * CSTR + cc + 4);
+    u32x4 y;
+    y[0] = pk2(a.x * __uint_as_float(g[0] << 16), a.y * __uint_as_float(g[0] & 0xffff0000u));
+    y[1] = pk2(a.z * __uint_as_float(g[1] << 16), a.w * __uint_as_float(g[1] & 0xffff0000u));
+    y[2] = pk2(b.x * __uint_as_float(g[2] << 16), b.y * __uint_as_float(g[2] & 0xffff0000u));
+    y[3] = pk2(b.z * __uint_as_float(g[3] << 16), b.w * __uint_as_float(g[3] & 0xffff0000u));
+    *(u32x4*)(p.MERGED() + (size_t)(m0 + row) * 1024 + n0 + cc) = y;
+  }
+}
+DI void g3_epi_b(const Params& p, const float* sC, const int m0, const int n0) {
+  const int txo2 = opaque_tid();
+#pragma unroll
+  for (int i = 0; i < 4; ++i) {
+    const int c = txo2 + 512 * i, row = c >> 4, cc = (c & 15) * 8;
+    const u32x4 g = *(const u32x4*)(p.GB() + (size_t)(m0 + row) * 1024 + n0 + cc);
+    const u32x4 yv = *(const u32x4*)(p.MERGED() + (size_t)(m0 + row) * 1024 + n0 + cc);
+    const float4 a = *(const float4*)(sC + row * CSTR + cc), b = *(const float4*)(sC + row * CSTR + cc + 4);
+    u32x4 o;
+    o[0] = pk2(__uint_as_float(yv[0] << 16) + a.x * __uint_as_float(g[0] << 16), __uint_as_float(yv[0] & 0xffff0000u) + a.y * __uint_as_float(g[0] & 0xffff0000u));
+    o[1] = pk2(__uint_as_float(yv[1] << 16) + a.z * __uint_as_float(g[1] << 16), __uint_as_float(yv[1] & 0xffff0000u) + a.w * __uint_as_float(g[1] & 0xffff0000u));
+    o[2] = pk2(__uint_as_float(yv[2] << 16) + b.x * __uint_as_float(g[2] << 16), __uint_as_float(yv[2] & 0xffff0000u) + b.y * __uint_as_float(g[2] & 0xffff0000u));
+    o[3] = pk2(__uint_as_float(yv[3] << 16) + b.z * __uint_as_float(g[3] << 16), __uint_as_float(yv[3] & 0xffff0000u) + b.w * __uint_as_float(g[3] & 0xffff0000u));
+    *(u32x4*)(p.MERGED() + (size_t)(m0 + row) * 1024 + n0 + cc) = o;
+  }
+}
 DI void phase_g3(const Params& p, char* smem) {
-  bf16_t* sA = (bf16_t*)smem;
-  bf16_t* sB = sA + 2 * GBUF;
+  bf16_t* shm = (bf16_t*)smem;
   float* sC = (float*)smem;
-  float* rs = (float*)(smem + 4 * GBUF * 2);
   const int xq = blockIdx.x & 7, lb = blockIdx.x >> 3, nlb = gridDim.x >> 3;
   const bool xmap = (gridDim.x & 7) == 0;
-  for (int t = xmap ? lb : (int)blockIdx.x; t < (xmap ? 128 : 1024); t += (xmap ? nlb : (int)gridDim.x)) {
-    const int rt = xmap ? (16 * xq + 8 * (t >> 6) + (t & 7)) : (t >> 3), ct = xmap ? ((t >> 3) & 7) : (t & 7);
-    const int m0 = rt * 128, n0 = ct * 128;
-    f32x16 acc[2][2];
-    zero_acc(acc);
-    gemm_mainloop<false>(p.OAg() + (size_t)m0 * 512, 512, p.WaT() + (size_t)n0 * 512, 512, 512, sA, sB, acc, rs);
-    acc_to_lds(acc, sC);
+  for (int t = xmap ? lb : (int)blockIdx.x; t < (xmap ? 32 : 256); t += (xmap ? nlb : (int)gridDim.x)) {
+    const int rt = xmap ? (8 * xq + (t & 7)) : (t >> 2), ct = xmap ? (t >> 3) : (t & 3);
+    const int m0 = rt * 256, n0 = ct * 256;
+    f32x4 acc[2][2][4][2];
+    zero_acc8(acc);
+    gemm8_tile(p.OAg() + (size_t)m0 * 512, p.WaT() + (size_t)n0 * 512, 512, shm, acc);
+#pragma unroll
+    for (int ai = 0; ai < 2; ++ai)
+#pragma unroll
+      for (int bj = 0; bj < 2; ++bj) {
+        __syncthreads();
+        accq_to_lds(acc[ai][bj], sC);
+        __syncthreads();
+        g3_epi_a(p, sC, m0 + ai * 128, n0 + bj * 128);
+      }
     __syncthreads();
-    const int txo = opaque_tid();
-#pragma unroll
-    for (int i = 0; i < 8; ++i) {
-      const int c = txo + 256 * i, row = c >> 4, cc = (c & 15) * 8;
-      const u32x4 g = *(const u32x4*)(p.GA() + (size_t)(m0 + row) * 1024 + n0 + cc);
-      const float4 a = *(const float4*)(sC + row * CSTR + cc), b = *(const float4*)(sC + row * CSTR + cc + 4);
-      u32x4 y;
-      y[0] = pk2(a.x * __uint_as_float(g[0] << 16), a.y * __uint_as_float(g[0] & 0xffff0000u));
-      y[1] = pk2(a.z * __uint_as_float(g[1] << 16), a.w * __uint_as_float(g[1] & 0xffff0000u));
-      y[2] = pk2(b.x * __uint_as_float(g[2] << 16), b.y * __uint_as_float(g[2] & 0xffff0000u));
-      y[3] = pk2(b.z * __uint_as_float(g[3] << 16), b.w * __uint_as_float(g[3] & 0xffff0000u));
-      *(u32x4*)(p.MERGED() + (size_t)(m0 + row) * 1024 + n0 + cc) = y;
-    }
+    zero_acc8(acc);
+    gemm8_tile(p.OBg() + (size_t)m0 * 512, p.WbT() + (size_t)n0 * 512, 512, shm, acc);
+#pragma unroll
+    for (int ai = 0; ai < 2; ++ai)
+#pragma unroll
+      for (int bj = 0; bj < 2; ++bj) {
+        __syncthreads();
+        accq_to_lds(acc[ai][bj], sC);
+        __syncthreads();
+        g3_epi_b(p, sC, m0 + ai * 128, n0 + bj * 128);
+      }
     __syncthreads();
-    zero_acc(acc);
-    gemm_mainloop<false>(p.OBg() + (size_t)m0 * 512, 512, p.WbT() + (size_t)n0 * 512, 512, 512, sA, sB, acc, rs);
-    acc_to_lds(acc, sC);
-    __syncthreads();
-    const int txo2 = opaque_tid();
-#pragma unroll
-    for (int i = 0; i < 8; ++i) {
-      const int c = txo2 + 256 * i, row = c >> 4, cc = (c & 15) * 8;
-      const u32x4 g = *(const u32x4*)(p.GB() + (size_t)(m0 + row) * 1024 + n0 + cc);
-      const u32x4 yv = *(const u32x4*)(p.MERGED() + (size_t)(m0 + row) * 1024 + n0 + cc);
-      const float4 a = *(const float4*)(sC + row * CSTR + cc), b = *(const float4*)(sC + row * CSTR + cc + 4);
-      u32x4 o;
-      o[0] = pk2(__uint_as_float(yv[0] << 16) + a.x * __uint_as_float(g[0] << 16), __uint_as_float(yv[0] & 0xffff0000u) + a.y * __uint_as_float(g[0] & 0xffff0000u));
-      o[1] = pk2(__uint_as_float(yv[1] << 16) + a.z * __uint_as_float(g[1] << 16), __uint_as_float(yv[1] & 0xffff0000u) + a.w * __uint_as_float(g[1] & 0xffff0000u));
-      o[2] = pk2(__uint_as_float(yv[2] << 16) + b.x * __uint_as_float(g[2] << 16), __uint_as_float(yv[2] & 0xffff0000u) + b.y * __uint_as_float(g[2] & 0xffff0000u));
-      o[3] = pk2(__uint_as_float(yv[3] << 16) + b.z * __uint_as_float(g[3] << 16), __uint_as_float(yv[3] & 0xffff0000u) + b.w * __uint_as_float(g[3] & 0xffff0000u));
-      *(u32x4*)(p.MERGED() + (size_t)(m0 + row) * 1024 + n0 + cc) = o;
-    }
-    __syncthreads();
-  }
-}
-
+  }
+}
+
+DI void g4_epi(const Params& p, const float* sC, const float* gt, const int m0, const int n0) {
+  const int txo = opaque_tid();
+#pragma unroll
+  for (int i = 0; i < 4; ++i) {
+    const int c = txo + 512 * i, row = c >> 4, cc = (c & 15) * 8;
+    const size_t go = (size_t)(m0 + row) * 1024 + n0 + cc;
+    const float4 x0 = *(const float4*)(p.x + go), x1 = *(const float4*)(p.x + go + 4);
+    const float4 a = *(const float4*)(sC + row * CSTR + cc), b = *(const float4*)(sC + row * CSTR + cc + 4);
+    const float4 g0 = *(const float4*)(gt + cc), g1 = *(const float4*)(gt + cc + 4);
+    float4 o0, o1;
+    o0.x = x0.x + g0.x * a.x; o0.y = x0.y + g0.y * a.y; o0.z = x0.z + g0.z * a.z; o0.w = x0.w + g0.w * a.w;
+    o1.x = x1.x + g1.x * b.x; o1.y = x1.y + g1.y * b.y; o1.z = x1.z + g1.z * b.z; o1.w = x1.w + g1.w * b.w;
+    *(float4*)(p.out + go) = o0;
+    *(float4*)(p.out + go + 4) = o1;
+  }
+}
 DI void phase_g4(const Params& p, char* smem) {
-  bf16_t* sA = (bf16_t*)smem;
-  bf16_t* sB = sA + 2 * GBUF;
+  bf16_t* shm = (bf16_t*)smem;
   float* sC = (float*)smem;
-  float* rs = (float*)(smem + 4 * GBUF * 2);
+  float* rs = (float*)(smem + 131072);
   const int xq = blockIdx.x & 7, lb = blockIdx.x >> 3, nlb = gridDim.x >> 3;
   const bool xmap = (gridDim.x & 7) == 0;
-  for (int t = xmap ? lb : (int)blockIdx.x; t < (xmap ? 128 : 1024); t += (xmap ? nlb : (int)gridDim.x)) {
-    const int rt = xmap ? (16 * xq + 8 * (t >> 6) + (t & 7)) : (t >> 3), ct = xmap ? ((t >> 3) & 7) : (t & 7);
-    const int m0 = rt * 128, n0 = ct * 128;
-    f32x16 acc[2][2];
-    zero_acc(acc);
-    if (threadIdx.x < 128) rs[threadIdx.x] = mod_get(p.MOD(), m0 >> 12, 2048 + n0 + threadIdx.x);
-    gemm_mainloop<false>(p.MERGED() + (size_t)m0 * 1024, 1024, p.WoT() + (size_t)n0 * 1024, 1024, 1024, sA, sB, acc, rs);
-    acc_to_lds(acc, sC);
-    __syncthreads();
-    const int txo = opaque_tid();
-#pragma unroll
-    for (int i = 0; i < 8; ++i) {
-      const int c = txo + 256 * i, row = c >> 4, cc = (c & 15) * 8;
-      const size_t go = (size_t)(m0 + row) * 1024 + n0 + cc;
-      const float4 x0 = *(const float4*)(p.x + go), x1 = *(const float4*)(p.x + go + 4);
-      const float4 a = *(const float4*)(sC + row * CSTR + cc), b = *(const float4*)(sC + row * CSTR + cc + 4);
-      const float4 g0 = *(const float4*)(rs + cc), g1 = *(const float4*)(rs + cc + 4);
-      float4 o0, o1;
-      o0.x = x0.x + g0.x * a.x; o0.y = x0.y + g0.y * a.y; o0.z = x0.z + g0.z * a.z; o0.w = x0.w + g0.w * a.w;
-      o1.x = x1.x + g1.x * b.x; o1.y = x1.y + g1.y * b.y; o1.z = x1.z + g1.z * b.z; o1.w = x1.w + g1.w * b.w;
-      *(float4*)(p.out + go) = o0;
-      *(float4*)(p.out + go + 4) = o1;
-    }
+  for (int t = xmap ? lb : (int)blockIdx.x; t < (xmap ? 32 : 256); t += (xmap ? nlb : (int)gridDim.x)) {
+    const int rt = xmap ? (8 * xq + (t & 7)) : (t >> 2), ct = xmap ? (t >> 3) : (t & 3);
+    const int m0 = rt * 256, n0 = ct * 256;
+    f32x4 acc[2][2][4][2];
+    zero_acc8(acc);
+    if (threadIdx.x < 256) rs[threadIdx.x] = mod_get(p.MOD(), m0 >> 12, 2048 + n0 + threadIdx.x);
+    gemm8_tile(p.MERGED() + (size_t)m0 * 1024, p.WoT() + (size_t)n0 * 1024, 1024, shm, acc);
+#pragma unroll
+    for (int ai = 0; ai < 2; ++ai)
+#pragma unroll
+      for (int bj = 0; bj < 2; ++bj) {
+        __syncthreads();
+        accq_to_lds(acc[ai][bj], sC);
+        __syncthreads();
+        g4_epi(p, sC, rs + bj * 128, m0 + ai * 128, n0 + bj * 128);
+      }
     __syncthreads();
   }
 }
 
 DI void phase_final(const Params& p) {
   const int lane = threadIdx.x & 63, w = threadIdx.x >> 6;
-  const int gw = blockIdx.x * 4 + w, nw = gridDim.x * 4;
+  const int gw = blockIdx.x * 8 + w, nw = gridDim.x * 8;
   for (int row = gw; row < NTOK; row += nw) {
     float* xr = p.out + (size_t)row * DM;
     float4 v[4];
@@ -1112,8 +1130,7 @@
     hipGetDevice(&dev);
     hipDeviceGetAttribute(&cus, hipDeviceAttributeMultiprocessorCount, dev);
     hipOccupancyMaxActiveBlocksPerMultiprocessor(&per_cu, mega_kernel<-1>, NTHREADS, 0);
-    if (per_cu > 2) per_cu = 2;
-    if (per_cu < 1) per_cu = 1;
+    per_cu = 1;
     grid_blocks = cus * per_cu;
   }
 #if MK_SPLIT
```

New measurement: 664.0 us. -8.0%, faster.
